# Kernel tuning notes

Measured on AMD Instinct MI355X. Metric: run time of the kernel, lower is better.

Reference implementation:

```python
"""Hybrid decoder trunk: 4 interleaved layers alternating two token mixers.

Layer i uses mixer (i mod 2): even layers use multi-head latent attention (MLA,
DeepSeek-V3 style: low-rank compressed q and kv, decoupled shared rotary key,
per-head QK RMS-norm, causal softmax). Odd layers use stick-breaking attention
(sigmoid break probabilities, log-space stick-breaking weights, strictly causal,
no positional encoding). Each layer is a single pre-RMSNorm sub-layer whose one
combined input projection also produces a SiLU gate of the branch width; the
gated branch output goes through one output projection and is added to the
residual stream.

Inputs:  x (BATCH, SEQ, D_MODEL) float32 plus per-layer weights stacked over the
         layers of each mixer type.
Output:  (BATCH, SEQ, D_MODEL).
"""
import jax, jax.numpy as jnp
from jax import lax

D_MODEL = 4096
BATCH = 4
SEQ = 2048
DEPTH = 4

N_MIXERS = 2
MLA_HEADS = 32
Q_LORA = 1024
KV_LORA = 512
NOPE_DIM = 128
ROPE_DIM = 64
V_DIM = 128
QK_DIM = NOPE_DIM + ROPE_DIM
MLA_WIDTH = MLA_HEADS * V_DIM
MLA_IN = Q_LORA + KV_LORA + ROPE_DIM + MLA_WIDTH
ROPE_THETA = 10000.0
SB_HEADS = 32
SB_DIM = 128
SB_WIDTH = SB_HEADS * SB_DIM
SB_IN = 4 * SB_WIDTH
Q_BLOCK = 128
EPS = 1e-6
N_MLA = (DEPTH + 1) // 2
N_SB = DEPTH // 2


def rms_norm(x, g):
    xf = x.astype(jnp.float32)
    y = xf * lax.rsqrt(jnp.mean(xf * xf, axis=-1, keepdims=True) + EPS)
    return (y * g.astype(jnp.float32)).astype(x.dtype)


def rope_tables(seq):
    inv = 1.0 / (ROPE_THETA ** (jnp.arange(0, ROPE_DIM, 2, dtype=jnp.float32) / ROPE_DIM))
    ang = jnp.arange(seq, dtype=jnp.float32)[:, None] * inv[None, :]
    return jnp.cos(ang), jnp.sin(ang)


def apply_rope(x, cos, sin):
    x1, x2 = jnp.split(x, 2, axis=-1)
    c = cos.astype(x.dtype)
    s = sin.astype(x.dtype)
    return jnp.concatenate([x1 * c - x2 * s, x1 * s + x2 * c], axis=-1)


def to_blocks(t):
    b, s, h, d = t.shape
    return jnp.moveaxis(t.reshape(b, s // Q_BLOCK, Q_BLOCK, h, d), 1, 0)


def from_blocks(t):
    nb, b, qb, h, d = t.shape
    return jnp.moveaxis(t, 0, 1).reshape(b, nb * qb, h * d)


def softmax_attend(q, k, v):
    """Causal softmax attention swept over 128-query blocks. q,k (B,S,H,QK), v (B,S,H,V)."""
    seq = q.shape[1]
    nb = seq // Q_BLOCK
    scale = QK_DIM ** -0.5
    kpos = jnp.arange(seq)

    def block(args):
        qblk, i = args
        qpos = i * Q_BLOCK + jnp.arange(Q_BLOCK)
        s = jnp.einsum('bqhd,bkhd->bhqk', qblk, k).astype(jnp.float32) * scale
        s = jnp.where(kpos[None, :] <= qpos[:, None], s, -jnp.inf)
        p = jax.nn.softmax(s, axis=-1).astype(v.dtype)
        return jnp.einsum('bhqk,bkhd->bqhd', p, v)

    out = lax.map(block, (to_blocks(q), jnp.arange(nb)))
    return from_blocks(out)


def stick_breaking_attend(q, k, v):
    """Strictly causal stick-breaking attention over 128-query blocks.
    A[t,s] = sigmoid(z_ts) * prod_{s<j<t} (1 - sigmoid(z_tj)), z = q.k/sqrt(d)."""
    seq = q.shape[1]
    nb = seq // Q_BLOCK
    scale = SB_DIM ** -0.5
    kpos = jnp.arange(seq)

    def block(args):
        qblk, i = args
        qpos = i * Q_BLOCK + jnp.arange(Q_BLOCK)
        z = jnp.einsum('bqhd,bkhd->bhqk', qblk, k).astype(jnp.float32) * scale
        mask = kpos[None, :] < qpos[:, None]
        log_beta = jax.nn.log_sigmoid(z)
        log_1m = jnp.where(mask, jax.nn.log_sigmoid(-z), 0.0)
        suffix = lax.cumsum(log_1m, axis=3, reverse=True) - log_1m
        w = jnp.where(mask, jnp.exp(log_beta + suffix), 0.0).astype(v.dtype)
        return jnp.einsum('bhqk,bkhd->bqhd', w, v)

    out = lax.map(block, (to_blocks(q), jnp.arange(nb)))
    return from_blocks(out)


def mla_layer(x, norm_g, w_in, q_a_g, w_qb, kv_a_g, w_kvb, q_norm_g, k_norm_g, w_out, cos, sin):
    b, s, _ = x.shape
    h = rms_norm(x, norm_g)
    proj = h @ w_in
    q_lat, kv_lat, k_pe, gate = jnp.split(
        proj, [Q_LORA, Q_LORA + KV_LORA, Q_LORA + KV_LORA + ROPE_DIM], axis=-1)
    q = (rms_norm(q_lat, q_a_g) @ w_qb).reshape(b, s, MLA_HEADS, QK_DIM)
    kv = (rms_norm(kv_lat, kv_a_g) @ w_kvb).reshape(b, s, MLA_HEADS, NOPE_DIM + V_DIM)
    k_nope, v = jnp.split(kv, [NOPE_DIM], axis=-1)
    k_pe_h = jnp.broadcast_to(k_pe[:, :, None, :], (b, s, MLA_HEADS, ROPE_DIM))
    k = jnp.concatenate([k_nope, k_pe_h], axis=-1)
    q = rms_norm(q, q_norm_g)
    k = rms_norm(k, k_norm_g)
    c, sn = cos[:, None, :], sin[:, None, :]
    q = jnp.concatenate([q[..., :NOPE_DIM], apply_rope(q[..., NOPE_DIM:], c, sn)], axis=-1)
    k = jnp.concatenate([k[..., :NOPE_DIM], apply_rope(k[..., NOPE_DIM:], c, sn)], axis=-1)
    o = softmax_attend(q, k, v)
    return x + (o * jax.nn.silu(gate)) @ w_out


def sb_layer(x, norm_g, w_in, w_out):
    b, s, _ = x.shape
    h = rms_norm(x, norm_g)
    q, k, v, gate = jnp.split(h @ w_in, 4, axis=-1)
    q = q.reshape(b, s, SB_HEADS, SB_DIM)
    k = k.reshape(b, s, SB_HEADS, SB_DIM)
    v = v.reshape(b, s, SB_HEADS, SB_DIM)
    o = stick_breaking_attend(q, k, v)
    return x + (o * jax.nn.silu(gate)) @ w_out


def setup_inputs(seed: int = 0) -> dict:
    key = jax.random.key(seed)
    ks = jax.random.split(key, 16)

    def w(k, shape, fan_in):
        return jax.random.normal(k, shape, jnp.float32) * (fan_in ** -0.5)

    def gain(k, shape):
        return 1.0 + 0.02 * jax.random.normal(k, shape, jnp.float32)

    return {
        "x": jax.random.normal(ks[0], (BATCH, SEQ, D_MODEL), jnp.float32),
        "mla_norm_g": gain(ks[1], (N_MLA, D_MODEL)),
        "mla_w_in": w(ks[2], (N_MLA, D_MODEL, MLA_IN), D_MODEL),
        "mla_q_a_g": gain(ks[3], (N_MLA, Q_LORA)),
        "mla_w_qb": w(ks[4], (N_MLA, Q_LORA, MLA_HEADS * QK_DIM), Q_LORA),
        "mla_kv_a_g": gain(ks[5], (N_MLA, KV_LORA)),
        "mla_w_kvb": w(ks[6], (N_MLA, KV_LORA, MLA_HEADS * (NOPE_DIM + V_DIM)), KV_LORA),
        "mla_q_norm_g": gain(ks[7], (N_MLA, QK_DIM)),
        "mla_k_norm_g": gain(ks[8], (N_MLA, QK_DIM)),
        "mla_w_out": w(ks[9], (N_MLA, MLA_WIDTH, D_MODEL), MLA_WIDTH),
        "sb_norm_g": gain(ks[10], (N_SB, D_MODEL)),
        "sb_w_in": w(ks[11], (N_SB, D_MODEL, SB_IN), D_MODEL),
        "sb_w_out": w(ks[12], (N_SB, SB_WIDTH, D_MODEL), SB_WIDTH),
    }


def reference(x, mla_norm_g, mla_w_in, mla_q_a_g, mla_w_qb, mla_kv_a_g, mla_w_kvb,
              mla_q_norm_g, mla_k_norm_g, mla_w_out, sb_norm_g, sb_w_in, sb_w_out):
    cos, sin = rope_tables(x.shape[1])
    h = x
    for i in range(DEPTH):
        j = i // N_MIXERS
        if i % N_MIXERS == 0:
            h = mla_layer(h, mla_norm_g[j], mla_w_in[j], mla_q_a_g[j], mla_w_qb[j],
                          mla_kv_a_g[j], mla_w_kvb[j], mla_q_norm_g[j], mla_k_norm_g[j],
                          mla_w_out[j], cos, sin)
        else:
            h = sb_layer(h, sb_norm_g[j], sb_w_in[j], sb_w_out[j])
    return h
```

## Files before the change

kernel.hip:

```cpp
#include <hip/hip_runtime.h>
#include <cstdio>
#include <cstdint>
namespace pg8 {
#define PG8_LAS __attribute__((address_space(3)))
typedef unsigned short bf16_t;
typedef short bf16x8 __attribute__((ext_vector_type(8)));
typedef float f32x4 __attribute__((ext_vector_type(4)));
typedef unsigned u32x4 __attribute__((ext_vector_type(4)));
constexpr int BM = 256, BK = 64, HALF = 128, HTB = HALF * BK * 2  , STAGE_BYTES = 8 * HTB, NXCD = 8, WGM = 8;

__host__ __device__ __forceinline__ int lds_byte(int r, int c) { const int st = (r >> 4) * 2 + (c >> 5), rr = r & 15, cc = c & 31, ob = rr * 64 + cc * 2; return st * 1024 + (ob ^ (((ob >> 9) & 1) << 5)); }
__host__ __device__ __forceinline__ void stage_rc(int b, int& R, int& C) { const int st = b / 1024, sb = b % 1024, swz = sb ^ (((sb >> 9) & 1) << 5); R = (st >> 1) * 16 + swz / 64; C = (st & 1) * 32 + (swz % 64) / 2; }
__host__ __device__ __forceinline__ int perm32(int rho) { const int n = rho >> 4, i = rho & 15; return 8 * (i >> 2) + 4 * n + (i & 3); }

struct Unit { int pm, pn; };
struct Gemm { const bf16_t* A; const bf16_t* Bt; int M, N, K, lda; };

struct StaticOrder {
    int nM, nN, nwg, G, c;
    __host__ __device__ void init(int M, int N, int G_, int c_) { nM = M / BM; nN = N / BM; nwg = nM * nN; G = G_; c = c_; }
    __host__ __device__ bool next(int i, Unit& u) const {
        const long L = (long)i * G + c; if (L >= nwg) return false;
        int wgid = (int)L; { const int q = nwg / NXCD, r = nwg % NXCD, xcd = wgid % NXCD, off = wgid / NXCD; wgid = (xcd < r ? xcd * (q + 1) : r * (q + 1) + (xcd - r) * q) + off; }
        const int nig = WGM * nN, gid = wgid / nig, fm = gid * WGM, gsz = (nM - fm) < WGM ? (nM - fm) : WGM;
        u.pm = fm + ((wgid % nig) % gsz); u.pn = (wgid % nig) / gsz; return true;
    }
    __device__ __forceinline__ void a_ready(const Unit&) const {}
    __device__ __forceinline__ void done(const Unit&) const {}
};

__device__ __forceinline__ unsigned cvt_pk_bf16(float lo, float hi) { unsigned r; asm volatile("v_cvt_pk_bf16_f32 %0, %1, %2" : "=v"(r) : "v"(lo), "v"(hi)); return r; }
struct EpiBf16 {
    static constexpr bool PERM = true, AFTER_DRAIN = false;
    bf16_t* O; int ldc;
    __device__ __forceinline__ void operator()(const f32x4 (&acc)[2][2][4][2], const Unit& u, int wr, int wc, int fr, int fq) const {
        const int row0 = u.pm * BM + wr * 64 + fr; const int col0 = u.pn * BM + wc * 32 + 8 * fq;
#pragma unroll
        for (int ai = 0; ai < 2; ++ai)
#pragma unroll
            for (int m = 0; m < 4; ++m) { bf16_t* rowp = O + (size_t)(row0 + ai * HALF + m * 16) * ldc + col0;
#pragma unroll
                for (int bj = 0; bj < 2; ++bj) { const f32x4 v0 = acc[ai][bj][m][0], v1 = acc[ai][bj][m][1];
                    u32x4 w; w.x = cvt_pk_bf16(v0[0], v0[1]); w.y = cvt_pk_bf16(v0[2], v0[3]); w.z = cvt_pk_bf16(v1[0], v1[1]); w.w = cvt_pk_bf16(v1[2], v1[3]);
                    *(u32x4*)(rowp + bj * HALF) = w; } }
    }
};
struct EpiResF32 {
    static constexpr bool PERM = true, AFTER_DRAIN = false;
    const float* base; float* out; int ldc;
    __device__ __forceinline__ void operator()(const f32x4 (&acc)[2][2][4][2], const Unit& u, int wr, int wc, int fr, int fq) const {
        const int row0 = u.pm * BM + wr * 64 + fr; const int col0 = u.pn * BM + wc * 32 + 8 * fq;
#pragma unroll
        for (int ai = 0; ai < 2; ++ai)
#pragma unroll
            for (int m = 0; m < 4; ++m) { const size_t off = (size_t)(row0 + ai * HALF + m * 16) * ldc + col0;
#pragma unroll
                for (int bj = 0; bj < 2; ++bj) {
                    const f32x4 b0 = *(const f32x4*)(base + off + bj * HALF), b1 = *(const f32x4*)(base + off + bj * HALF + 4);
                    *(f32x4*)(out + off + bj * HALF) = b0 + acc[ai][bj][m][0]; *(f32x4*)(out + off + bj * HALF + 4) = b1 + acc[ai][bj][m][1]; } }
    }
};

constexpr float SS_FIX = 1048576.f, SS_UNFIX = 1.f / 1048576.f;
__device__ __forceinline__ float rstd_of(const unsigned long long* ss, int row, float inv_n) { return 1.f / sqrtf((float)ss[row] * (SS_UNFIX * inv_n) + 1e-6f); }
__device__ __forceinline__ void ss_add(unsigned long long* ss, int row, float part, int fq) {
    part += __shfl_xor(part, 16); part += __shfl_xor(part, 32);
    if (fq == 0) atomicAdd(ss + row, (unsigned long long)(part * SS_FIX));
}
template <int SSMODE> struct EpiBf16S {
    static constexpr bool PERM = true, AFTER_DRAIN = false;
    bf16_t* O; int ldc; const unsigned long long* ss_in; float inv_n; unsigned long long* ss1; unsigned long long* ss2;
    __device__ __forceinline__ void operator()(const f32x4 (&acc)[2][2][4][2], const Unit& u, int wr, int wc, int fr, int fq) const {
        const int row0 = u.pm * BM + wr * 64 + fr; const int col0 = u.pn * BM + wc * 32 + 8 * fq;
#pragma unroll
        for (int ai = 0; ai < 2; ++ai)
#pragma unroll
            for (int m = 0; m < 4; ++m) { const int row = row0 + ai * HALF + m * 16; const float rs = rstd_of(ss_in, row, inv_n); bf16_t* rowp = O + (size_t)row * ldc + col0; float part = 0.f;
#pragma unroll
                for (int bj = 0; bj < 2; ++bj) { const f32x4 v0 = acc[ai][bj][m][0] * rs, v1 = acc[ai][bj][m][1] * rs;
                    if (SSMODE == 1) part += (v0[0] * v0[0] + v0[1] * v0[1]) + (v0[2] * v0[2] + v0[3] * v0[3]) + (v1[0] * v1[0] + v1[1] * v1[1]) + (v1[2] * v1[2] + v1[3] * v1[3]);
                    u32x4 w; w.x = cvt_pk_bf16(v0[0], v0[1]); w.y = cvt_pk_bf16(v0[2], v0[3]); w.z = cvt_pk_bf16(v1[0], v1[1]); w.w = cvt_pk_bf16(v1[2], v1[3]);
                    *(u32x4*)(rowp + bj * HALF) = w; }
                if (SSMODE == 1) { if (u.pn < 6) ss_add(u.pn < 4 ? ss1 : ss2, row, part, fq); } }
    }
};
struct EpiResF32X {
    static constexpr bool PERM = true, AFTER_DRAIN = false;
    const float* base; float* out; int ldc; bf16_t* xb; unsigned long long* ss;
    __device__ __forceinline__ void operator()(const f32x4 (&acc)[2][2][4][2], const Unit& u, int wr, int wc, int fr, int fq) const {
        const int row0 = u.pm * BM + wr * 64 + fr; const int col0 = u.pn * BM + wc * 32 + 8 * fq;
#pragma unroll
        for (int ai = 0; ai < 2; ++ai)
#pragma unroll
            for (int m = 0; m < 4; ++m) { const int row = row0 + ai * HALF + m * 16; const size_t off = (size_t)row * ldc + col0; float part = 0.f;
#pragma unroll
                for (int bj = 0; bj < 2; ++bj) {
                    const f32x4 b0 = *(const f32x4*)(base + off + bj * HALF), b1 = *(const f32x4*)(base + off + bj * HALF + 4);
                    const f32x4 o0 = b0 + acc[ai][bj][m][0], o1 = b1 + acc[ai][bj][m][1];
                    *(f32x4*)(out + off + bj * HALF) = o0; *(f32x4*)(out + off + bj * HALF + 4) = o1;
                    if (xb) { part += (o0[0] * o0[0] + o0[1] * o0[1]) + (o0[2] * o0[2] + o0[3] * o0[3]) + (o1[0] * o1[0] + o1[1] * o1[1]) + (o1[2] * o1[2] + o1[3] * o1[3]);
                        u32x4 w; w.x = cvt_pk_bf16(o0[0], o0[1]); w.y = cvt_pk_bf16(o0[2], o0[3]); w.z = cvt_pk_bf16(o1[0], o1[1]); w.w = cvt_pk_bf16(o1[2], o1[3]);
                        *(u32x4*)(xb + off + bj * HALF) = w; } }
                if (xb) ss_add(ss, row, part, fq); }
    }
};

template <class Epi, class Sched, bool ALIGN_EPI = false, bool SP2 = false>
__device__ __forceinline__ void gemm_phase(PG8_LAS unsigned char* lds, const Gemm g, const Sched& S, const Epi& E) {
    int tid_l = threadIdx.x; asm volatile("" : "+v"(tid_l));
    const int tid = tid_l, wid = __builtin_amdgcn_readfirstlane(tid >> 6), lane = tid & 63, wr = wid >> 2, wc = wid & 3, fr = lane & 15, fq = lane >> 4;
    const int K = g.K, nt = K / BK;
    unsigned voffA[2], voffB[2];
#pragma unroll
    for (int i = 0; i < 2; ++i) { int R, C; stage_rc(tid * 16 + i * 8192, R, C); const int Rb = Epi::PERM ? ((R & ~31) + perm32(R & 31)) : R;
        voffA[i] = (unsigned)(R * g.lda + C) * 2u; voffB[i] = (unsigned)(Rb * K + C) * 2u; }
    const size_t kstep = (size_t)(BK * 2);
    const size_t hstep = (size_t)HALF * K * 2;
    const size_t tstep = 2 * hstep;
    const size_t hstepA = (size_t)HALF * g.lda * 2, tstepA = 2 * hstepA;
    const unsigned ldsw = (unsigned)wid * 1024u;
    const int aoff = lds_byte(wr * 64 + fr, fq * 8), boff = lds_byte(wc * 32 + fr, fq * 8);
#define PG8_SA(b, h) (((b) * 2 + (h)) * HTB)
#define PG8_SB(b, h) ((4 + (b) * 2 + (h)) * HTB)
#define PG8_STAGE(bufoff, gbase, voff) do { _Pragma("unroll") for (int _i = 0; _i < 2; ++_i) \
        __builtin_amdgcn_global_load_lds((const unsigned*)((const char*)(gbase) + (voff)[_i]), (PG8_LAS unsigned*)(lds + (bufoff) + ldsw + _i * 8192), 16, 0, 0); } while (0)
#define PG8_LDA(dst, b, h) do { _Pragma("unroll") for (int m = 0; m < 4; ++m) _Pragma("unroll") for (int k = 0; k < 2; ++k) dst[m][k] = *(const PG8_LAS bf16x8*)(lds + PG8_SA(b, h) + aoff + m * 2048 + k * 1024); } while (0)
#define PG8_LDB(dst, b, h) do { _Pragma("unroll") for (int n = 0; n < 2; ++n) _Pragma("unroll") for (int k = 0; k < 2; ++k) dst[n][k] = *(const PG8_LAS bf16x8*)(lds + PG8_SB(b, h) + boff + n * 2048 + k * 1024); } while (0)
#define PG8_MMA(ai, bj, At, Bt) do { __builtin_amdgcn_s_setprio(1); _Pragma("unroll") for (int m = 0; m < 4; ++m) _Pragma("unroll") for (int n = 0; n < 2; ++n) _Pragma("unroll") for (int k = 0; k < 2; ++k) \
        acc[ai][bj][m][n] = __builtin_amdgcn_mfma_f32_16x16x32_bf16(Bt[n][k], At[m][k], acc[ai][bj][m][n], 0, 0, 0); __builtin_amdgcn_s_setprio(0); } while (0)
#define PG8_WAIT_V(n) asm volatile("s_waitcnt vmcnt(" #n ")" ::: "memory")
#define PG8_WAIT_L(n) asm volatile("s_waitcnt lgkmcnt(" #n ")" ::: "memory")
#define PG8_BAR __builtin_amdgcn_s_barrier()
#define PG8_SCHED __builtin_amdgcn_sched_barrier(0)
    Unit cur, nxt; int ui = 0;
    if (!S.next(0, cur)) return;
    f32x4 acc[2][2][4][2];
#pragma unroll
    for (int a = 0; a < 2; ++a)
#pragma unroll
        for (int b = 0; b < 2; ++b)
#pragma unroll
            for (int m = 0; m < 4; ++m)
#pragma unroll
                for (int n = 0; n < 2; ++n) acc[a][b][m][n] = (f32x4){0.f, 0.f, 0.f, 0.f};
    bf16x8 At[4][2], B0[2][2], B1[2][2];
    const char* cA = (const char*)g.A + (size_t)cur.pm * tstepA; const char* cB = (const char*)g.Bt + (size_t)cur.pn * tstep;
    S.a_ready(cur);
    if constexpr (SP2) {
        PG8_STAGE(PG8_SB(0, 0), cB, voffB); PG8_STAGE(PG8_SB(0, 1), cB + hstep, voffB); PG8_STAGE(PG8_SA(0, 0), cA, voffA); PG8_STAGE(PG8_SA(0, 1), cA + hstepA, voffA);
        if (wr == 1) PG8_BAR;
        PG8_WAIT_V(2); PG8_BAR;
        PG8_STAGE(PG8_SB(1, 0), cB + kstep, voffB); PG8_STAGE(PG8_SA(1, 0), cA + kstep, voffA); PG8_STAGE(PG8_SB(1, 1), cB + hstep + kstep, voffB);
        PG8_WAIT_V(6); PG8_BAR;
    } else {
        PG8_STAGE(PG8_SB(0, 0), cB, voffB); PG8_STAGE(PG8_SA(0, 0), cA, voffA); PG8_STAGE(PG8_SB(0, 1), cB + hstep, voffB); PG8_STAGE(PG8_SA(0, 1), cA + hstepA, voffA);
        if (wr == 1) PG8_BAR;
        PG8_WAIT_V(4); PG8_BAR;
        PG8_STAGE(PG8_SB(1, 0), cB + kstep, voffB); PG8_STAGE(PG8_SA(1, 0), cA + kstep, voffA); PG8_STAGE(PG8_SB(1, 1), cB + hstep + kstep, voffB);
        PG8_WAIT_V(6); PG8_BAR;
    }
    for (;;) {
        const bool has_next = S.next(ui + 1, nxt);
        const char* nA = has_next ? (const char*)g.A + (size_t)nxt.pm * tstepA : cA; const char* nB = has_next ? (const char*)g.Bt + (size_t)nxt.pn * tstep : cB;
        for (int t = 0; t < nt; t += 2) {
            const bool last = (t == nt - 2);
            const char* a1 = cA + (size_t)(t + 1) * kstep;
            const char* a2 = last ? nA : cA + (size_t)(t + 2) * kstep; const char* b2 = last ? nB : cB + (size_t)(t + 2) * kstep;
            const char* a3 = a2 + kstep; const char* b3 = b2 + kstep;
            if (last && has_next) S.a_ready(nxt);
            if constexpr (SP2) {
            PG8_LDB(B0, 0, 0); PG8_LDB(B1, 0, 1); PG8_SCHED; PG8_LDA(At, 0, 0); PG8_STAGE(PG8_SA(1, 1), a1 + hstepA, voffA);
            PG8_WAIT_V(8); PG8_WAIT_L(0); PG8_BAR; PG8_MMA(0, 0, At, B0); PG8_MMA(0, 1, At, B1); PG8_BAR; PG8_SCHED;
            PG8_LDA(At, 0, 1); PG8_STAGE(PG8_SB(0, 0), b2, voffB); PG8_STAGE(PG8_SB(0, 1), b2 + hstep, voffB); PG8_STAGE(PG8_SA(0, 0), a2, voffA);
            PG8_WAIT_V(8); PG8_WAIT_L(0); PG8_BAR; PG8_MMA(1, 0, At, B0); PG8_MMA(1, 1, At, B1); PG8_BAR; PG8_SCHED;
            PG8_LDB(B0, 1, 0); PG8_LDB(B1, 1, 1); PG8_SCHED; PG8_LDA(At, 1, 0); PG8_STAGE(PG8_SA(0, 1), a2 + hstepA, voffA);
            PG8_WAIT_V(8); PG8_WAIT_L(0); PG8_BAR; PG8_MMA(0, 0, At, B0); PG8_MMA(0, 1, At, B1); PG8_BAR; PG8_SCHED;
            PG8_LDA(At, 1, 1); PG8_STAGE(PG8_SB(1, 0), b3, voffB); PG8_STAGE(PG8_SB(1, 1), b3 + hstep, voffB); PG8_STAGE(PG8_SA(1, 0), a3, voffA);
            PG8_WAIT_V(8); PG8_WAIT_L(0); PG8_BAR; PG8_MMA(1, 0, At, B0); PG8_MMA(1, 1, At, B1); PG8_BAR; PG8_SCHED;
            } else {
            PG8_LDB(B0, 0, 0); PG8_SCHED; PG8_LDA(At, 0, 0); PG8_STAGE(PG8_SA(1, 1), a1 + hstepA, voffA);
            PG8_WAIT_L(8); PG8_BAR; PG8_WAIT_L(0); PG8_MMA(0, 0, At, B0); PG8_BAR; PG8_SCHED;
            PG8_LDB(B1, 0, 1); PG8_STAGE(PG8_SB(0, 0), b2, voffB);
            PG8_BAR; PG8_WAIT_L(0); PG8_MMA(0, 1, At, B1); PG8_BAR;
            PG8_LDA(At, 0, 1); PG8_STAGE(PG8_SA(0, 0), a2, voffA);
            PG8_BAR; PG8_WAIT_L(0); PG8_MMA(1, 0, At, B0); PG8_BAR; PG8_SCHED;
            PG8_STAGE(PG8_SB(0, 1), b2 + hstep, voffB);
            PG8_WAIT_V(6); PG8_BAR; PG8_MMA(1, 1, At, B1); PG8_BAR;
            PG8_LDB(B0, 1, 0); PG8_SCHED; PG8_LDA(At, 1, 0); PG8_STAGE(PG8_SA(0, 1), a2 + hstepA, voffA);
            PG8_WAIT_L(8); PG8_BAR; PG8_WAIT_L(0); PG8_MMA(0, 0, At, B0); PG8_BAR; PG8_SCHED;
            PG8_LDB(B1, 1, 1); PG8_STAGE(PG8_SB(1, 0), b3, voffB);
            PG8_BAR; PG8_WAIT_L(0); PG8_MMA(0, 1, At, B1); PG8_BAR;
            PG8_LDA(At, 1, 1); PG8_STAGE(PG8_SA(1, 0), a3, voffA);
            PG8_BAR; PG8_WAIT_L(0); PG8_MMA(1, 0, At, B0); PG8_BAR; PG8_SCHED;
            PG8_STAGE(PG8_SB(1, 1), b3 + hstep, voffB);
            PG8_WAIT_V(6); PG8_BAR; PG8_MMA(1, 1, At, B1); PG8_BAR;
            }
        }
        if constexpr (ALIGN_EPI) { if (wr == 0) PG8_BAR; }
        if constexpr (!Epi::AFTER_DRAIN) { E(acc, cur, wr, wc, fr, fq); S.done(cur); }
        if (!has_next) break;
#pragma unroll
        for (int a = 0; a < 2; ++a)
#pragma unroll
            for (int b = 0; b < 2; ++b)
#pragma unroll
                for (int m = 0; m < 4; ++m)
#pragma unroll
                    for (int n = 0; n < 2; ++n) acc[a][b][m][n] = (f32x4){0.f, 0.f, 0.f, 0.f};
        cur = nxt; cA = nA; cB = nB; ++ui;
        if constexpr (ALIGN_EPI) { if (wr == 1) PG8_BAR; }
    }
    PG8_WAIT_V(0);
    if constexpr (!ALIGN_EPI) { if (wr == 0) PG8_BAR; }
    PG8_BAR;
    if constexpr (Epi::AFTER_DRAIN) { E.fused(acc, cur, wr, wc, fr, fq, lds, wid, lane); S.done(cur); }
#undef PG8_SA
#undef PG8_SB
#undef PG8_STAGE
#undef PG8_LDA
#undef PG8_LDB
#undef PG8_MMA
#undef PG8_WAIT_V
#undef PG8_WAIT_L
#undef PG8_BAR
#undef PG8_SCHED
}
}
#ifndef PG8_SP2
#define PG8_SP2 true
#endif
#ifndef PG8_ALIGN
#define PG8_ALIGN true
#endif

constexpr int NWAVES = 8;
#ifndef MK_ONE_LAUNCH
#define MK_ONE_LAUNCH 1
#endif
#ifndef FAST_ATTN_MLA
#define FAST_ATTN_MLA 1
#endif
#ifndef FAST_ATTN_SB
#define FAST_ATTN_SB 1
#endif

#define PROBE_NREP 1
#define REP_P0 1
#define REP_THIN 1
#define REP_ATT0 1
#define REP_ATT1 1
#define REP_G1 1
#define REP_G3 1
#define REP_G8 1
constexpr int M = 8192, DM = 4096, SEQ = 2048, NH = 32;
constexpr int MLA_IN = 5696, MLA_INP = 5888, QL = 1024, KVL = 512, QKD = 192, NQ = NH * QKD, NKV = NH * 256;
constexpr int C_KVLAT = 1024, C_KPE = 1536, C_GATE = 1600;
constexpr int SB_IN = 16384, C_SBK = 4096, C_SBV = 8192, C_SBG = 12288;
constexpr float EPS = 1e-6f;
constexpr float Q_SCALE_MLA = 0.07216878364870323f * 1.4426950408889634f;
constexpr float Q_SCALE_SB = 0.08838834764831845f * 1.4426950408889634f;
constexpr int N_PHASES = 17;

constexpr size_t MiB = 1u << 20;
constexpr size_t WS_CTL = 0, CTL_ZERO_BYTES = 1 * MiB;
constexpr size_t WS_ROPE = 1 * MiB;
constexpr size_t WS_W = 2 * MiB, W_LAYER = 258 * MiB;
constexpr size_t W_IN_MLA = 0, W_QB = 46 * MiB, W_KVB = 58 * MiB, W_OUT_MLA = 66 * MiB, W_IN_SB = 98 * MiB, W_OUT_SB = 226 * MiB;
constexpr size_t WS_ACT = WS_W + 2 * W_LAYER;
constexpr size_t A_XN = WS_ACT, A_PROJ = WS_ACT + 64 * MiB, A_QN = WS_ACT + 320 * MiB, A_KVN = WS_ACT + 336 * MiB, A_QRAW = WS_ACT + 344 * MiB,
                 A_KVRAW = WS_ACT + 440 * MiB, A_Q = WS_ACT + 568 * MiB, A_K = WS_ACT + 664 * MiB, A_OG = WS_ACT + 760 * MiB, WS_END = WS_ACT + 824 * MiB;
constexpr int CW_TMO = 0, CW_BAR = 4096;
constexpr size_t WS_SS = 64 * 1024, SS_BYTES = 64 * 1024;

constexpr int RING_OFF = 0, RING_BYTES = 131072;
constexpr int LDSCTL_OFF = RING_BYTES, MISC_OFF = LDSCTL_OFF + 320;
constexpr int LDS_BYTES = 147456;

#define GAS __attribute__((address_space(1)))
#define LAS __attribute__((address_space(3)))
typedef unsigned short bf16;
typedef unsigned v4u __attribute__((ext_vector_type(4)));
typedef unsigned v2u __attribute__((ext_vector_type(2)));
typedef float f32x4 __attribute__((ext_vector_type(4)));
typedef GAS unsigned gu32;
#define RLX_AGENT __ATOMIC_RELAXED, __HIP_MEMORY_SCOPE_AGENT
#define LDS_WAIT() asm volatile("s_waitcnt lgkmcnt(0)" ::: "memory")
__device__ __forceinline__ float bf_lo(unsigned w) { return __uint_as_float(w << 16); }
__device__ __forceinline__ float bf_hi(unsigned w) { return __uint_as_float(w & 0xffff0000u); }
__device__ __forceinline__ unsigned pk2(float lo, float hi) { return pg8::cvt_pk_bf16(lo, hi); }
__device__ __forceinline__ void unpack8(v4u w, float (&f)[8]) { f[0] = bf_lo(w.x); f[1] = bf_hi(w.x); f[2] = bf_lo(w.y); f[3] = bf_hi(w.y); f[4] = bf_lo(w.z); f[5] = bf_hi(w.z); f[6] = bf_lo(w.w); f[7] = bf_hi(w.w); }
__device__ __forceinline__ v4u pack8(const float (&f)[8]) { v4u w; w.x = pk2(f[0], f[1]); w.y = pk2(f[2], f[3]); w.z = pk2(f[4], f[5]); w.w = pk2(f[6], f[7]); return w; }

#define XB_TMO      128
#define XB_XCNT(j)  (256  + 64 * (j))
#define XB_XSUB(j)  (1280 + 64 * (j))
#define XB_XGEN(j)  (2304 + 64 * (j))
#define XB_TOP      3328
#define XB_TOPGEN   3392
#define XCD_BAR_WORDS 3456
#define XB_SPIN_CAP (1u << 18)

__device__ __forceinline__ unsigned xb_ld(unsigned* p)              { return __hip_atomic_load(p, __ATOMIC_RELAXED, __HIP_MEMORY_SCOPE_AGENT); }
__device__ __forceinline__ unsigned xb_add(unsigned* p, unsigned v) { return __hip_atomic_fetch_add(p, v, __ATOMIC_RELAXED, __HIP_MEMORY_SCOPE_AGENT); }
__device__ __forceinline__ unsigned xb_xcc_id() { return (unsigned)__builtin_amdgcn_s_getreg((3 << 11) | 20) & 0xFu; }
#define XB_SPIN(cond, bar) do { unsigned _sp = 0; while (cond) { __builtin_amdgcn_s_sleep(1); \
    if ((++_sp & 255u) == 0u) { if (xb_ld(&(bar)[XB_TMO])) break; if (_sp > XB_SPIN_CAP) { atomicAdd(&(bar)[XB_TMO], 1u); break; } } } } while (0)

struct XcdBarrier {
    unsigned* bar; unsigned x;
    volatile LAS unsigned* st;
};

__device__ __forceinline__ XcdBarrier xcd_barrier_post(unsigned* bar, volatile LAS unsigned* st) {
    XcdBarrier b; b.bar = bar; b.x = xb_xcc_id(); b.st = st;
    if (threadIdx.x == 0) (void)xb_add(&bar[XB_XCNT(b.x)], 1u);
    return b;
}
__device__ __forceinline__ void xcd_barrier_complete(unsigned* bar, unsigned x, unsigned& nloc, unsigned& nx) {
    const unsigned G = gridDim.x * gridDim.y * gridDim.z;
    unsigned sum, cnt, mine, sp = 0u;
    for (;;) {
        sum = 0u; cnt = 0u; mine = 0u;
#pragma unroll
        for (unsigned j = 0; j < 16; ++j) { const unsigned c = xb_ld(&bar[XB_XCNT(j)]); sum += c; cnt += (c > 0u) ? 1u : 0u; mine = (j == x) ? c : mine; }
        if (sum == G) break;
        __builtin_amdgcn_s_sleep(1);
        if ((++sp & 255u) == 0u) { if (xb_ld(&bar[XB_TMO])) break; if (sp > XB_SPIN_CAP) { atomicAdd(&bar[XB_TMO], 1u); break; } }
    }
    nloc = mine > 0u ? mine : 1u; nx = cnt > 0u ? cnt : 1u;
}

__device__ __forceinline__ void xcd_barrier(const XcdBarrier& b) {
    asm volatile("s_waitcnt vmcnt(0)" ::: "memory");
    __syncthreads();
    if (threadIdx.x == 0) {
        unsigned* bar = b.bar;
        __builtin_amdgcn_s_waitcnt(0);
        unsigned nloc = b.st[0], nx = b.st[1];
        if (nloc == 0u) { xcd_barrier_complete(bar, b.x, nloc, nx); b.st[0] = nloc; b.st[1] = nx; }
        const unsigned old = xb_add(&bar[XB_XSUB(b.x)], 1u);
        const unsigned gen = old / nloc;
        if (old + 1u == (gen + 1u) * nloc) {
            __builtin_amdgcn_fence(__ATOMIC_RELEASE, "agent");
            asm volatile("s_waitcnt vmcnt(0)" ::: "memory");
            const unsigned og = xb_add(&bar[XB_TOP], 1u);
            const unsigned tg = og / nx;
            if (og + 1u == (tg + 1u) * nx) xb_add(&bar[XB_TOPGEN], 1u);
            else XB_SPIN(xb_ld(&bar[XB_TOPGEN]) == tg, bar);
            __builtin_amdgcn_fence(__ATOMIC_ACQUIRE, "agent");
            xb_add(&bar[XB_XGEN(b.x)], 1u);
            asm volatile("s_waitcnt vmcnt(0)" ::: "memory");
        } else {
            XB_SPIN(xb_ld(&bar[XB_XGEN(b.x)]) == gen, bar);
            __builtin_amdgcn_fence(__ATOMIC_ACQUIRE, "agent");
            asm volatile("s_waitcnt vmcnt(0)" ::: "memory");
        }
    }
    __syncthreads();
}

#define LAUNDER_V(x) asm volatile("" : "+v"(x))
__device__ __forceinline__ float wave_sum(float v) {
#pragma unroll
    for (int o = 1; o < 64; o <<= 1) v += __shfl_xor(v, o);
    return v;
}
__device__ __forceinline__ void p0_transpose_item(const float* W, int K, int N, bf16* WT, LAS float* scr, int item, int lane, int nscale, float scale, const float* kg) {
    const int nblk = N / 64, kb = item / nblk, nb = item % nblk, k0 = 64 * kb, n0 = 64 * nb;
    const int rr = lane >> 4, c4 = (lane & 15) * 4;
    f32x4 v[16];
#pragma unroll
    for (int i = 0; i < 16; ++i) v[i] = *(const GAS f32x4*)(W + (size_t)(k0 + 4 * i + rr) * N + n0 + c4);
#pragma unroll
    for (int i = 0; i < 16; ++i) { const int k = 4 * i + rr; *(LAS f32x4*)(scr + k * 64 + (c4 ^ ((k >> 3) * 4))) = v[i]; }
    LDS_WAIT(); asm volatile("" ::: "memory");
    const int c = lane & 7, nl = lane >> 3;
    f32x4 ga = (f32x4){1.f, 1.f, 1.f, 1.f}, gb = ga;
    if (kg) { ga = *(const GAS f32x4*)(kg + k0 + 8 * c); gb = *(const GAS f32x4*)(kg + k0 + 8 * c + 4); }
#pragma unroll
    for (int j = 0; j < 8; ++j) { const int n = nl + 8 * j; const LAS float* s = scr + (8 * c) * 64 + (n ^ (4 * c));
        const float sc = (n0 + n) < nscale ? scale : 1.f;
        v4u o; o.x = pk2(s[0 * 64] * (sc * ga.x), s[1 * 64] * (sc * ga.y)); o.y = pk2(s[2 * 64] * (sc * ga.z), s[3 * 64] * (sc * ga.w)); o.z = pk2(s[4 * 64] * (sc * gb.x), s[5 * 64] * (sc * gb.y)); o.w = pk2(s[6 * 64] * (sc * gb.z), s[7 * 64] * (sc * gb.w));
        *(GAS v4u*)(WT + (size_t)(n0 + n) * K + k0 + 8 * c) = o; }
    LDS_WAIT(); asm volatile("" ::: "memory");
}
__device__ __forceinline__ void p0_transpose(const float* W, int K, int N, bf16* WT, LAS float* scr, int gw, int NGW, int lane, const float* kg = nullptr, int nscale = 0, float scale = 1.f) {
    LAUNDER_V(lane);
    const int items = (K / 64) * (N / 64);
    for (int it = gw; it < items; it += NGW) p0_transpose_item(W, K, N, WT, scr, it, lane, nscale, scale, kg);
}
__device__ __forceinline__ void x_to_bf16_rows(const float* x, bf16* xb, unsigned long long* ss, int gw, int NGW, int lane) {
    LAUNDER_V(lane);
    for (int m = 2 * gw; m < M; m += 2 * NGW) {
        const GAS f32x4* xr = (const GAS f32x4*)(x + (size_t)m * DM) + lane;
        f32x4 v[16], w[16]; float s = 0.f, t = 0.f;
#pragma unroll
        for (int j = 0; j < 16; ++j) { v[j] = xr[64 * j]; w[j] = xr[DM / 4 + 64 * j]; }
#pragma unroll
        for (int j = 0; j < 16; ++j) { s += (v[j].x * v[j].x + v[j].y * v[j].y) + (v[j].z * v[j].z + v[j].w * v[j].w); t += (w[j].x * w[j].x + w[j].y * w[j].y) + (w[j].z * w[j].z + w[j].w * w[j].w); }
#pragma unroll
        for (int o = 1; o < 64; o <<= 1) { s += __shfl_xor(s, o); t += __shfl_xor(t, o); }
        if (lane == 0) { ss[m] = (unsigned long long)(s * pg8::SS_FIX); ss[m + 1] = (unsigned long long)(t * pg8::SS_FIX); }
        GAS v2u* o8 = (GAS v2u*)(xb + (size_t)m * DM) + lane;
#pragma unroll
        for (int j = 0; j < 16; ++j) { v2u o, q; o.x = pk2(v[j].x, v[j].y); o.y = pk2(v[j].z, v[j].w); o8[64 * j] = o; q.x = pk2(w[j].x, w[j].y); q.y = pk2(w[j].z, w[j].w); o8[DM / 4 + 64 * j] = q; }
    }
}
__device__ __forceinline__ void prep_half_head(const v4u (&w)[12], const LAS float* gl, int half, const float* cs, const float* sn, bf16* dst) {
    float ss = 0.f;
#pragma unroll
    for (int c = 0; c < 12; ++c) { float f[8]; unpack8(w[c], f);
#pragma unroll
        for (int e = 0; e < 8; ++e) ss += f[e] * f[e]; }
    ss += __shfl_xor(ss, 1);
    const float r = 1.f / sqrtf(ss * (1.f / QKD) + EPS);
    const LAS float* g = gl + half * 96;
#pragma unroll
    for (int c = 0; c < 4; ++c) { float f[8]; unpack8(w[c], f); const f32x4 ga = *(const LAS f32x4*)(g + c * 8), gb = *(const LAS f32x4*)(g + c * 8 + 4);
        f[0] *= r * ga.x; f[1] *= r * ga.y; f[2] *= r * ga.z; f[3] *= r * ga.w; f[4] *= r * gb.x; f[5] *= r * gb.y; f[6] *= r * gb.z; f[7] *= r * gb.w;
        *(GAS v4u*)(dst + c * 8) = pack8(f); }
#pragma unroll
    for (int c = 0; c < 4; ++c) { float a[8], b[8], o1[8], o2[8]; unpack8(w[4 + c], a); unpack8(w[8 + c], b);
        const f32x4 ga0 = *(const LAS f32x4*)(g + 32 + c * 8), ga1 = *(const LAS f32x4*)(g + 32 + c * 8 + 4), gb0 = *(const LAS f32x4*)(g + 64 + c * 8), gb1 = *(const LAS f32x4*)(g + 64 + c * 8 + 4);
        const float gA[8] = {ga0.x, ga0.y, ga0.z, ga0.w, ga1.x, ga1.y, ga1.z, ga1.w}, gB[8] = {gb0.x, gb0.y, gb0.z, gb0.w, gb1.x, gb1.y, gb1.z, gb1.w};
#pragma unroll
        for (int e = 0; e < 8; ++e) { const float x1 = a[e] * r * gA[e], x2 = b[e] * r * gB[e]; const float cc = half ? cs[c * 8 + e] : 1.f, s_ = half ? sn[c * 8 + e] : 0.f;
            o1[e] = x1 * cc - x2 * s_; o2[e] = x1 * s_ + x2 * cc; }
        *(GAS v4u*)(dst + (4 + c) * 8) = pack8(o1); *(GAS v4u*)(dst + (8 + c) * 8) = pack8(o2); }
}
__device__ __forceinline__ void prep_qk(const bf16* qraw, const bf16* kvraw, const bf16* proj, const float* gq, const float* gk, const float* ropec, const float* ropes, bf16* Qo, bf16* Ko,
                                        LAS float* gl, int gw, int NGW, int tid) {
    LAUNDER_V(tid);
    if (tid < QKD) { gl[tid] = gq[tid] * Q_SCALE_MLA; gl[QKD + tid] = gk[tid]; }
    __syncthreads();
    const int lane = tid & 63, h = lane >> 1, half = lane & 1;
    for (int m = gw; m < M; m += NGW) {
        const int pos = m & (SEQ - 1);
        const float* cs = ropec + pos * 32; const float* sn = ropes + pos * 32;
        v4u qw[12], kw[12];
        const bf16* qsrc = qraw + (size_t)m * NQ + h * QKD + half * 96;
        const bf16* ksrc = kvraw + (size_t)m * NKV + h * 256 + half * 96;
        const bf16* psrc = proj + (size_t)m * MLA_INP + C_KPE;
#pragma unroll
        for (int c = 0; c < 12; ++c) qw[c] = *(const GAS v4u*)(qsrc + c * 8);
#pragma unroll
        for (int c = 0; c < 12; ++c) kw[c] = (half == 0 || c < 4) ? *(const GAS v4u*)(ksrc + c * 8) : *(const GAS v4u*)(psrc + (c - 4) * 8);
        prep_half_head(qw, gl, half, cs, sn, Qo + (size_t)m * NQ + h * QKD + half * 96);
        prep_half_head(kw, gl + QKD, half, cs, sn, Ko + (size_t)m * NQ + h * QKD + half * 96);
    }
    __syncthreads();
}

template <int MODE>
__device__ __forceinline__ void naive_attn(LAS unsigned char* lds, const bf16* Qp, int qpitch, int qhs, const bf16* Kp, int kpitch, int khs, const bf16* Vp, int vpitch, int vhs,
                                           const bf16* Gp, int gpitch, bf16* Op, int G, int bid, int tid) {
    LAUNDER_V(tid);
    constexpr int DQK = MODE == 0 ? 192 : 128, DP = DQK / 8, KCH = DQK / 8;
    LAS float* Ks = (LAS float*)lds; LAS float* Vs = Ks + 64 * DQK;
    const int r = tid >> 3, c = tid & 7;
    for (int item = bid; item < 128 * 16; item += G) {
        const int bh = item >> 4, pp = item & 15, b = bh >> 5, h = bh & 31;
        for (int pass = 0; pass < 2; ++pass) {
            const int qb = pass ? 31 - pp : pp, t = qb * 64 + r; const size_t mrow = (size_t)b * SEQ + t;
            float q[DP];
#pragma unroll
            for (int j = 0; j < DP / 8; ++j) { float f[8]; unpack8(*(const GAS v4u*)(Qp + mrow * qpitch + h * qhs + c * DP + j * 8), f);
#pragma unroll
                for (int e = 0; e < 8; ++e) q[j * 8 + e] = f[e]; }
            float acc[16];
#pragma unroll
            for (int j = 0; j < 16; ++j) acc[j] = 0.f;
            float m_run = -__builtin_inff(), l = 0.f, suffix = 0.f;
            for (int ti = 0; ti <= qb; ++ti) {
                const int kt = MODE == 0 ? ti : qb - ti;
                __syncthreads();
#pragma unroll
                for (int i2 = 0; i2 < KCH * 64 / 512; ++i2) { const int ch = tid + 512 * i2, key = ch / KCH, cc = ch % KCH; float f[8];
                    unpack8(*(const GAS v4u*)(Kp + ((size_t)b * SEQ + kt * 64 + key) * kpitch + h * khs + cc * 8), f);
                    *(LAS f32x4*)(Ks + key * DQK + cc * 8) = (f32x4){f[0], f[1], f[2], f[3]}; *(LAS f32x4*)(Ks + key * DQK + cc * 8 + 4) = (f32x4){f[4], f[5], f[6], f[7]}; }
#pragma unroll
                for (int i2 = 0; i2 < 2; ++i2) { const int ch = tid + 512 * i2, key = ch >> 4, cc = ch & 15; float f[8];
                    unpack8(*(const GAS v4u*)(Vp + ((size_t)b * SEQ + kt * 64 + key) * vpitch + h * vhs + cc * 8), f);
                    *(LAS f32x4*)(Vs + key * 128 + cc * 8) = (f32x4){f[0], f[1], f[2], f[3]}; *(LAS f32x4*)(Vs + key * 128 + cc * 8 + 4) = (f32x4){f[4], f[5], f[6], f[7]}; }
                __syncthreads();
                for (int kki = 0; kki < 64; ++kki) {
                    const int kk = MODE == 0 ? kki : 63 - kki, s = kt * 64 + kk;
                    float dot = 0.f;
#pragma unroll
                    for (int j = 0; j < DP / 4; ++j) { const f32x4 kv = *(const LAS f32x4*)(Ks + kk * DQK + c * DP + j * 4); dot += q[j * 4] * kv.x + q[j * 4 + 1] * kv.y + q[j * 4 + 2] * kv.z + q[j * 4 + 3] * kv.w; }
                    dot += __shfl_xor(dot, 1); dot += __shfl_xor(dot, 2); dot += __shfl_xor(dot, 4);
                    float vv[16];
#pragma unroll
                    for (int j = 0; j < 4; ++j) { const f32x4 x = *(const LAS f32x4*)(Vs + kk * 128 + c * 16 + j * 4); vv[j * 4] = x.x; vv[j * 4 + 1] = x.y; vv[j * 4 + 2] = x.z; vv[j * 4 + 3] = x.w; }
                    if (MODE == 0) {
                        if (s <= t) { const float mn = fmaxf(m_run, dot), a = exp2f(m_run - mn), p = exp2f(dot - mn); l = l * a + p; m_run = mn;
#pragma unroll
                            for (int j = 0; j < 16; ++j) acc[j] = acc[j] * a + p * vv[j]; }
                    } else {
                        if (s < t) { const float z = dot * 0.6931471805599453f, lb = fminf(z, 0.f) - log1pf(expf(-fabsf(z))), w = expf(lb + suffix); suffix += lb - z;
#pragma unroll
                            for (int j = 0; j < 16; ++j) acc[j] += w * vv[j]; }
                    }
                }
            }
            const float inv = MODE == 0 ? 1.f / l : 1.f;
#pragma unroll
            for (int j = 0; j < 2; ++j) { float g[8], o[8]; unpack8(*(const GAS v4u*)(Gp + mrow * gpitch + h * 128 + c * 16 + j * 8), g);
#pragma unroll
                for (int e = 0; e < 8; ++e) o[e] = acc[j * 8 + e] * inv * g[e] / (1.f + expf(-g[e]));
                *(GAS v4u*)(Op + mrow * DM + h * 128 + c * 16 + j * 8) = pack8(o); }
        }
    }
    __syncthreads();
}


namespace fa {
typedef short bf16x8 __attribute__((ext_vector_type(8)));
typedef short s16x4 __attribute__((ext_vector_type(4)));
typedef float f32x16 __attribute__((ext_vector_type(16)));
#define FA_SBAR() __builtin_amdgcn_sched_barrier(0)
constexpr int SHM_V = 16384;
__device__ __forceinline__ int v_st(int k, int c) { const int kk = (k & ~0xC) | ((k & 4) << 1) | ((k & 8) >> 1); return ((kk >> 3) * 4 + (c >> 5)) * 512 + ((kk & 7) * 32 + (c & 31)) * 2; }
__device__ __forceinline__ int v_rd_base(int lane) { return ((lane & 3) << 3) | (((lane >> 2) & 3) << 6) | (((lane >> 4) & 1) << 5) | (((lane >> 5) & 1) << 8); }
__device__ __forceinline__ unsigned cvtpk(float lo, float hi) { unsigned r; asm volatile("v_cvt_pk_bf16_f32 %0, %1, %2" : "=v"(r) : "v"(lo), "v"(hi)); return r; }
__device__ __forceinline__ bf16x8 pack8p(const f32x16& p, int b) { v4u w = {cvtpk(p[b + 0], p[b + 1]), cvtpk(p[b + 2], p[b + 3]), cvtpk(p[b + 4], p[b + 5]), cvtpk(p[b + 6], p[b + 7])}; return __builtin_bit_cast(bf16x8, w); }
__device__ __forceinline__ float ex2(float x) { return __builtin_amdgcn_exp2f(x); }
__device__ __forceinline__ float lg2(float x) { return __builtin_amdgcn_logf(x); }

template <int MODE>
__device__ __forceinline__ void attn_phase(LAS unsigned char* lds, const bf16* Qp, int qpitch, int qhs, const bf16* Kp, int kpitch, int khs, const bf16* Vp, int vpitch, int vhs,
                                           const bf16* Gp, int gpitch, bf16* Op, int G, int vcu, LAS unsigned* ecnt) {
    constexpr int DQK = MODE == 0 ? 192 : 128, ND = DQK / 16, NDR = ND, KPITCH = DQK * 2, SHM_K = 64 * KPITCH, KP = SHM_K / 8192, VOFF = 3 * SHM_K, VR = MODE == 0 ? 3 : 4, QROFF = VOFF + VR * SHM_V;
    constexpr bool STAG = MODE == 1;
    int tid_l = threadIdx.x; asm volatile("" : "+v"(tid_l));
    const int tid = tid_l, wid = __builtin_amdgcn_readfirstlane(tid >> 6), lane = tid & 63, r32 = lane & 31, hi = lane >> 5;
    const bool late = STAG && wid >= 4;
    unsigned koff[KP], voff[2];
#pragma unroll
    for (int i = 0; i < KP; ++i) { const int L = (wid * KP + i) * 1024 + lane * 16, v = L / KPITCH, sb = L % KPITCH;
        const int swz = MODE == 0 ? (((v >> 1) & 7) << 4) : ((v & 15) << 4), cb = sb ^ swz, vi = v & 31;
        const int key = (v & 32) + (vi & 3) + 4 * (vi >> 3) + 16 * ((vi >> 2) & 1);
        koff[i] = (unsigned)(key * kpitch + (cb >> 1)); }
#pragma unroll
    for (int i = 0; i < 2; ++i) { const int L = (wid * 2 + i) * 1024 + lane * 16, sub = L >> 9, within = L & 511, kk = (sub >> 2) * 8 + (within >> 6);
        const int u = (kk & ~0xC) | ((kk & 4) << 1) | ((kk & 8) >> 1);
        const int key = (u & ~0x18) | ((u & 8) << 1) | ((u & 16) >> 1);
        const int c = (sub & 3) * 32 + ((within & 63) >> 4) * 8;
        voff[i] = (unsigned)(key * vpitch + c); }
    const int kswz = MODE == 0 ? (((r32 >> 1) & 7) << 4) : ((r32 & 15) << 4);
    const int krow = r32 * KPITCH;
    const int vb0 = (int)(uintptr_t)lds + VOFF + v_rd_base(lane);
    LAS unsigned char* qrl = lds + QROFF + wid * 4096 + lane * 16;
    const float NEG_INF = -__builtin_inff();
    constexpr float SB_CUT = -160.f;
    int un = 0;
    if (MODE == 1) { if (tid < 64) ecnt[tid] = 0u; asm volatile("s_waitcnt lgkmcnt(0)\n\ts_barrier" ::: "memory"); }

    for (int item = vcu; item < 512; item += G) {
        const int bh = item >> 2, pp = item & 3, b = bh >> 5, h = bh & 31;
        const bf16* Kh = Kp + (size_t)b * SEQ * kpitch + h * khs; const bf16* Vh = Vp + (size_t)b * SEQ * vpitch + h * vhs;
        for (int pass = 0; pass < 2; ++pass) {
            const int qb = pass ? pp : 7 - pp, qlo = qb * 256 + wid * 32, NT = 4 * (qb + 1), jmax = (qlo + 31) >> 6;
            const size_t mrow = (size_t)b * SEQ + qlo + r32;
            bf16x8 qr[NDR];
#pragma unroll
            for (int d0 = 0; d0 < NDR; ++d0) qr[d0] = *(const bf16x8*)(Qp + mrow * qpitch + h * qhs + d0 * 16 + hi * 8);
            if (MODE == 0) {
#pragma unroll
                for (int d0 = NDR; d0 < ND; ++d0) *(LAS bf16x8*)(qrl + (d0 - NDR) * 1024) = *(const bf16x8*)(Qp + mrow * qpitch + h * qhs + d0 * 16 + hi * 8);
            }
            f32x16 o[4];
#pragma unroll
            for (int d0 = 0; d0 < 4; ++d0) o[d0] = f32x16{};
            float m_reg = -1e30f, l_reg = 0.f, carry = 0.f; bool wdone = false, pend = false;
            bf16x8 pa0, pa1, pa2, pa3;
            LAS unsigned* ebank = ecnt + (un & 1) * 32;
#define FA_DMA(j, kbuf, vbuf) do { const bf16* kb_ = Kh + (size_t)(j) * 64 * kpitch; const bf16* vb_ = Vh + (size_t)(j) * 64 * vpitch; \
            _Pragma("unroll") for (int i_ = 0; i_ < KP; ++i_) __builtin_amdgcn_global_load_lds((const unsigned*)(kb_ + koff[i_]), (LAS unsigned*)(lds + (kbuf) * SHM_K + (wid * KP + i_) * 1024), 16, 0, 0); \
            _Pragma("unroll") for (int i_ = 0; i_ < 2; ++i_) __builtin_amdgcn_global_load_lds((const unsigned*)(vb_ + voff[i_]), (LAS unsigned*)(lds + VOFF + (vbuf) * SHM_V + (wid * 2 + i_) * 1024), 16, 0, 0); } while (0)
#define FA_WAITBAR() asm volatile("s_waitcnt vmcnt(0) lgkmcnt(0)\n\ts_barrier" ::: "memory")
#define FA_WAITBAR1() asm volatile("s_waitcnt vmcnt(%0) lgkmcnt(0)\n\ts_barrier" :: "i"(KP + 2) : "memory")
#define FA_TRRD(dst, off) asm volatile("ds_read_b64_tr_b16 %0, %1 offset:%2" : "=&v"(dst) : "v"(vbase), "i"(off) : "memory")
#define FA_PV_D0(d0) do { s16x4 l0, l1, l2, l3, h0, h1, h2, h3; constexpr int b_ = (d0) * 512; \
            FA_TRRD(l0, b_); FA_TRRD(h0, b_ + 2048); FA_TRRD(l1, b_ + 4096); FA_TRRD(h1, b_ + 6144); FA_TRRD(l2, b_ + 8192); FA_TRRD(h2, b_ + 10240); FA_TRRD(l3, b_ + 12288); FA_TRRD(h3, b_ + 14336); \
            asm volatile("s_waitcnt lgkmcnt(0)" ::: "memory"); FA_SBAR(); \
            o[d0] = __builtin_amdgcn_mfma_f32_32x32x16_bf16((bf16x8){l0[0], l0[1], l0[2], l0[3], h0[0], h0[1], h0[2], h0[3]}, pa0, o[d0], 0, 0, 0); \
            o[d0] = __builtin_amdgcn_mfma_f32_32x32x16_bf16((bf16x8){l1[0], l1[1], l1[2], l1[3], h1[0], h1[1], h1[2], h1[3]}, pa1, o[d0], 0, 0, 0); \
            o[d0] = __builtin_amdgcn_mfma_f32_32x32x16_bf16((bf16x8){l2[0], l2[1], l2[2], l2[3], h2[0], h2[1], h2[2], h2[3]}, pa2, o[d0], 0, 0, 0); \
            o[d0] = __builtin_amdgcn_mfma_f32_32x32x16_bf16((bf16x8){l3[0], l3[1], l3[2], l3[3], h3[0], h3[1], h3[2], h3[3]}, pa3, o[d0], 0, 0, 0); } while (0)
#define FA_PV(vbuf) do { const int vbase = vb0 + (vbuf) * SHM_V; FA_PV_D0(0); FA_PV_D0(1); FA_PV_D0(2); FA_PV_D0(3); } while (0)

            FA_DMA(MODE == 0 ? 0 : NT - 1, 0, 0);
            FA_DMA(MODE == 0 ? 1 : NT - 2, 1, 1);
            FA_WAITBAR1();
            if (MODE == 1) { if (tid < 32) ecnt[((un + 1) & 1) * 32 + tid] = 0u; ++un; }
            int vbuf = 0, kbuf = 0;
            for (int t = 0; t < NT; ++t) {
                const int j = MODE == 0 ? t : NT - 1 - t, vnext = vbuf == VR - 1 ? 0 : vbuf + 1, vprev = vbuf == 0 ? VR - 1 : vbuf - 1, knext = kbuf == 2 ? 0 : kbuf + 1;
                if (t + 2 < NT) { const int jn = MODE == 0 ? t + 2 : NT - 3 - t; const int k2 = knext == 2 ? 0 : knext + 1, v2 = vnext == VR - 1 ? 0 : vnext + 1; FA_DMA(jn, k2, v2); }
                if (late && pend) { FA_PV(vprev); pend = false; }
                if (j <= jmax && !(MODE == 1 && wdone)) {
                    f32x16 p0 = f32x16{}, p1 = f32x16{};
                    const LAS unsigned char* kt_ = lds + kbuf * SHM_K + krow;
#pragma unroll
                    for (int d0 = 0; d0 < ND; ++d0) { const int cb = d0 * 32 + hi * 16; const LAS unsigned char* a = kt_ + (cb ^ kswz);
                        const bf16x8 k0 = *(const LAS bf16x8*)a, k1 = *(const LAS bf16x8*)(a + 32 * KPITCH);
                        const bf16x8 qf = d0 < NDR ? qr[d0 < NDR ? d0 : 0] : *(const LAS bf16x8*)(qrl + (d0 - NDR) * 1024);
                        p0 = __builtin_amdgcn_mfma_f32_32x32x16_bf16(k0, qf, p0, 0, 0, 0); p1 = __builtin_amdgcn_mfma_f32_32x32x16_bf16(k1, qf, p1, 0, 0, 0); }
                    const int kb = j * 64, dq = qlo + r32 - kb - 16 * hi;
                    if (MODE == 0) {
                        if (kb + 63 > qlo) {
#pragma unroll
                            for (int r = 0; r < 16; ++r) { if (r > dq) p0[r] = NEG_INF; if (r + 32 > dq) p1[r] = NEG_INF; } }
                        float pmax = p0[0];
#pragma unroll
                        for (int r = 1; r < 16; ++r) pmax = fmaxf(pmax, p0[r]);
#pragma unroll
                        for (int r = 0; r < 16; ++r) pmax = fmaxf(pmax, p1[r]);
                        { auto rr = __builtin_amdgcn_permlane32_swap(__float_as_uint(pmax), __float_as_uint(pmax), false, false); pmax = fmaxf(__uint_as_float(rr[0]), __uint_as_float(rr[1])); }
                        if (!__all(pmax - m_reg <= 11.5f)) { const float mn = fmaxf(m_reg, pmax), alpha = ex2(m_reg - mn); m_reg = mn; l_reg *= alpha;
#pragma unroll
                            for (int d0 = 0; d0 < 4; ++d0)
#pragma unroll
                                for (int r = 0; r < 16; ++r) o[d0][r] *= alpha; }
                        float ps = 0.f;
#pragma unroll
                        for (int r = 0; r < 16; ++r) { p0[r] = ex2(p0[r] - m_reg); p1[r] = ex2(p1[r] - m_reg); ps += p0[r] + p1[r]; }
                        l_reg += ps;
                    } else {
                        f32x16 e0, e1;
#pragma unroll
                        for (int r = 0; r < 16; ++r) { const float t0 = p0[r], t1 = p1[r];
                            const float b0 = fminf(t0, 0.f) - lg2(1.f + ex2(-fabsf(t0))), b1 = fminf(t1, 0.f) - lg2(1.f + ex2(-fabsf(t1)));
                            p0[r] = b0; e0[r] = b0 - t0; p1[r] = b1; e1[r] = b1 - t1; }
                        if (kb + 63 >= qlo) {
#pragma unroll
                            for (int r = 0; r < 16; ++r) { if (r >= dq) { p0[r] = NEG_INF; e0[r] = 0.f; } if (r + 32 >= dq) { p1[r] = NEG_INF; e1[r] = 0.f; } } }
                        float s0 = 0.f, s1 = 0.f;
#pragma unroll
                        for (int r = 15; r >= 0; --r) { const float x0 = e0[r], x1 = e1[r]; e0[r] = s0; e1[r] = s1; s0 += x0; s1 += x1; }
                        const auto r1 = __builtin_amdgcn_permlane32_swap(__float_as_uint(s0), __float_as_uint(s1), false, false);
                        const auto r2 = __builtin_amdgcn_permlane32_swap(__float_as_uint(s1), __float_as_uint(s0), false, false);
                        const float ps0 = __uint_as_float(hi ? r2[0] : r1[1]), ps1 = __uint_as_float(hi ? r1[0] : r2[1]);
                        const float off1 = carry + (hi ? 0.f : ps1), off0 = carry + s1 + ps1 + (hi ? 0.f : ps0);
                        carry += (s0 + s1) + (ps0 + ps1);
#pragma unroll
                        for (int r = 0; r < 16; ++r) { p0[r] = ex2(p0[r] + (e0[r] + off0)); p1[r] = ex2(p1[r] + (e1[r] + off1)); }
                        if (__all(carry < SB_CUT)) wdone = true;
                    }
                    pa0 = pack8p(p0, 0); pa1 = pack8p(p0, 8); pa2 = pack8p(p1, 0); pa3 = pack8p(p1, 8);
                    if (late) pend = true; else FA_PV(vbuf);
                }
                if (MODE == 1 && wdone && lane == 0) __hip_atomic_fetch_add(ebank + t, 1u, __ATOMIC_RELAXED, __HIP_MEMORY_SCOPE_WORKGROUP);
                if (t + 2 < NT) FA_WAITBAR1(); else FA_WAITBAR();
                if (MODE == 1) { if (*(volatile LAS unsigned*)(ebank + t) == 8u) { vbuf = vnext; break; } }
                vbuf = vnext; kbuf = knext;
            }
            if (late && pend) { const int vprev = vbuf == 0 ? VR - 1 : vbuf - 1; FA_PV(vprev); pend = false; }
            float inv = 1.f;
            if (MODE == 0) { auto rr = __builtin_amdgcn_permlane32_swap(__float_as_uint(l_reg), __float_as_uint(l_reg), false, false); inv = 1.f / (__uint_as_float(rr[0]) + __uint_as_float(rr[1])); }
            int lane_e = lane; asm volatile("" : "+v"(lane_e));
            const size_t mrow_e = (size_t)b * SEQ + qlo + (lane_e & 31);
            const bf16* grow = Gp + mrow_e * gpitch + h * 128 + 4 * (lane_e >> 5); bf16* orow = Op + mrow_e * DM + h * 128 + 4 * (lane_e >> 5);
#pragma unroll
            for (int d0 = 0; d0 < 4; ++d0)
#pragma unroll
                for (int g4 = 0; g4 < 4; ++g4) { const v2u gw2 = *(const GAS v2u*)(grow + d0 * 32 + g4 * 8);
                    const float g0 = bf_lo(gw2.x), g1 = bf_hi(gw2.x), g2 = bf_lo(gw2.y), g3 = bf_hi(gw2.y);
                    const float y0 = o[d0][g4 * 4 + 0] * inv * g0 * __builtin_amdgcn_rcpf(1.f + ex2(-1.4426950408889634f * g0)), y1 = o[d0][g4 * 4 + 1] * inv * g1 * __builtin_amdgcn_rcpf(1.f + ex2(-1.4426950408889634f * g1));
                    const float y2 = o[d0][g4 * 4 + 2] * inv * g2 * __builtin_amdgcn_rcpf(1.f + ex2(-1.4426950408889634f * g2)), y3 = o[d0][g4 * 4 + 3] * inv * g3 * __builtin_amdgcn_rcpf(1.f + ex2(-1.4426950408889634f * g3));
                    v2u w; w.x = cvtpk(y0, y1); w.y = cvtpk(y2, y3); *(GAS v2u*)(orow + d0 * 32 + g4 * 8) = w; }
            asm volatile("s_waitcnt lgkmcnt(0)\n\ts_barrier" ::: "memory");
        }
    }
#undef FA_DMA
#undef FA_WAITBAR
#undef FA_WAITBAR1
#undef FA_TRRD
#undef FA_PV_D0
#undef FA_PV
}
}
struct Args { const float* in[13]; float* out; unsigned char* ws; int ph_lo, ph_hi; };
__global__ void __launch_bounds__(NWAVES * 64, 2) hybrid_fwd(Args args) {
    extern __shared__ __attribute__((aligned(16))) unsigned char lds_raw[];
    LAS unsigned char* lds = (LAS unsigned char*)lds_raw;
    volatile LAS unsigned* MISC = (volatile LAS unsigned*)(lds + MISC_OFF);
    const int tid = threadIdx.x, lane = tid & 63, wave = __builtin_amdgcn_readfirstlane(tid >> 6);
    const int G = gridDim.x, bx = blockIdx.x;
    const int vcu = (G % 8 == 0) ? (bx % 8) * (G / 8) + bx / 8 : bx;
    const int gw = vcu * NWAVES + wave, NGW = G * NWAVES;
    unsigned char* ws = args.ws;
    gu32* ctl = (gu32*)(ws + WS_CTL);
    for (int u = tid; u < (LDS_BYTES - LDSCTL_OFF) / 4; u += NWAVES * 64) ((LAS unsigned*)(lds + LDSCTL_OFF))[u] = 0u;
    __syncthreads();
#if MK_ONE_LAUNCH
    XcdBarrier bar = xcd_barrier_post((unsigned*)(ctl + CW_BAR), MISC + 8);
#define GRID_BAR() xcd_barrier(bar)
#else
    (void)MISC; (void)ctl;
#define GRID_BAR() do { } while (0)
#endif
    const int lo = args.ph_lo, hi = args.ph_hi;
#define IN(k) (lo <= (k) && (k) < hi)
#define SEAM(k) do { if (IN(k) && IN((k) + 1)) GRID_BAR(); } while (0)
    const float* x_in = args.in[0]; float* out = args.out;
    float* ropec = (float*)(ws + WS_ROPE); float* ropes = ropec + SEQ * 32;
    bf16* XB = (bf16*)(ws + A_XN); bf16* PROJ = (bf16*)(ws + A_PROJ);
    bf16* QRAW = (bf16*)(ws + A_QRAW); bf16* KVRAW = (bf16*)(ws + A_KVRAW); bf16* Qb = (bf16*)(ws + A_Q); bf16* Kb = (bf16*)(ws + A_K); bf16* OG = (bf16*)(ws + A_OG);
    unsigned long long* SSX = (unsigned long long*)(ws + WS_SS);
    unsigned long long* SSQ = SSX + 4 * M; unsigned long long* SSKV = SSX + 6 * M;

    if (IN(0)) {
        LAS float* scr = (LAS float*)(lds + RING_OFF + wave * 16384);
        x_to_bf16_rows(x_in, XB, SSX, gw, NGW, lane);
        for (int j = 0; j < 2; ++j) {
            unsigned char* wl = ws + WS_W + (size_t)j * W_LAYER;
            p0_transpose(args.in[2] + (size_t)j * DM * MLA_IN, DM, MLA_IN, (bf16*)(wl + W_IN_MLA), scr, gw, NGW, lane, args.in[1] + (size_t)j * DM);
            p0_transpose(args.in[4] + (size_t)j * QL * NQ, QL, NQ, (bf16*)(wl + W_QB), scr, gw, NGW, lane, args.in[3] + (size_t)j * QL);
            p0_transpose(args.in[6] + (size_t)j * KVL * NKV, KVL, NKV, (bf16*)(wl + W_KVB), scr, gw, NGW, lane, args.in[5] + (size_t)j * KVL);
            p0_transpose(args.in[9] + (size_t)j * DM * DM, DM, DM, (bf16*)(wl + W_OUT_MLA), scr, gw, NGW, lane);
            p0_transpose(args.in[11] + (size_t)j * DM * SB_IN, DM, SB_IN, (bf16*)(wl + W_IN_SB), scr, gw, NGW, lane, args.in[10] + (size_t)j * DM, DM, Q_SCALE_SB);
            p0_transpose(args.in[12] + (size_t)j * DM * DM, DM, DM, (bf16*)(wl + W_OUT_SB), scr, gw, NGW, lane);
            GAS v4u* pad = (GAS v4u*)(wl + W_IN_MLA + (size_t)MLA_IN * DM * 2);
            for (int i = vcu * 512 + tid; i < (MLA_INP - MLA_IN) * DM * 2 / 16; i += G * 512) pad[i] = (v4u){0u, 0u, 0u, 0u};
        }
        for (int i = vcu * 512 + tid; i < SEQ * 32; i += G * 512) { const int pos = i >> 5, p = i & 31;
            const float inv = 1.0f / powf(10000.0f, (float)(2 * p) / 64.0f), ang = (float)pos * inv; ropec[i] = cosf(ang); ropes[i] = sinf(ang); }
    }
    SEAM(0);

    for (int L = 0; L < 2; ++L) {
        const int pb = 1 + 8 * L;
        unsigned char* wl = ws + WS_W + (size_t)L * W_LAYER;
        const float* xa = (L == 0) ? x_in : (const float*)out;
        if (IN(pb + 0)) { pg8::Gemm g{XB, (const bf16*)(wl + W_IN_MLA), M, MLA_INP, DM, DM}; pg8::StaticOrder S; S.init(M, MLA_INP, G, bx);
            pg8::EpiBf16S<1> E{PROJ, MLA_INP, SSX + (size_t)(2 * L) * M, 1.f / DM, SSQ + (size_t)L * M, SSKV + (size_t)L * M};
            pg8::gemm_phase<pg8::EpiBf16S<1>, pg8::StaticOrder, PG8_ALIGN, PG8_SP2>(lds + RING_OFF, g, S, E); }
        SEAM(pb + 0);
        if (IN(pb + 1)) {
            { pg8::Gemm g{PROJ, (const bf16*)(wl + W_QB), M, NQ, QL, MLA_INP}; pg8::StaticOrder S; S.init(M, NQ, G, bx);
              pg8::EpiBf16S<0> E{QRAW, NQ, SSQ + (size_t)L * M, 1.f / QL, nullptr, nullptr}; pg8::gemm_phase<pg8::EpiBf16S<0>, pg8::StaticOrder, PG8_ALIGN, PG8_SP2>(lds + RING_OFF, g, S, E); }
            { pg8::Gemm g{PROJ + C_KVLAT, (const bf16*)(wl + W_KVB), M, NKV, KVL, MLA_INP}; pg8::StaticOrder S; S.init(M, NKV, G, bx);
              pg8::EpiBf16S<0> E{KVRAW, NKV, SSKV + (size_t)L * M, 1.f / KVL, nullptr, nullptr}; pg8::gemm_phase<pg8::EpiBf16S<0>, pg8::StaticOrder, PG8_ALIGN, PG8_SP2>(lds + RING_OFF, g, S, E); }
        }
        SEAM(pb + 1);
        if (IN(pb + 2)) prep_qk(QRAW, KVRAW, PROJ, args.in[7] + (size_t)L * QKD, args.in[8] + (size_t)L * QKD, ropec, ropes, Qb, Kb, (LAS float*)(lds + RING_OFF), gw, NGW, tid);
        SEAM(pb + 2);
#if FAST_ATTN_MLA
        if (IN(pb + 3)) fa::attn_phase<0>(lds, Qb, NQ, QKD, Kb, NQ, QKD, KVRAW + 128, NKV, 256, PROJ + C_GATE, MLA_INP, OG, G, vcu, (LAS unsigned*)(lds + LDSCTL_OFF));
#else
        if (IN(pb + 3)) naive_attn<0>(lds, Qb, NQ, QKD, Kb, NQ, QKD, KVRAW + 128, NKV, 256, PROJ + C_GATE, MLA_INP, OG, G, bx, tid);
#endif
        SEAM(pb + 3);
        if (IN(pb + 4)) { pg8::Gemm g{OG, (const bf16*)(wl + W_OUT_MLA), M, DM, DM, DM}; pg8::StaticOrder S; S.init(M, DM, G, bx);
            pg8::EpiResF32X E{xa, out, DM, XB, SSX + (size_t)(2 * L + 1) * M}; pg8::gemm_phase<pg8::EpiResF32X, pg8::StaticOrder, PG8_ALIGN, PG8_SP2>(lds + RING_OFF, g, S, E); }
        SEAM(pb + 4);
        if (IN(pb + 5)) { pg8::Gemm g{XB, (const bf16*)(wl + W_IN_SB), M, SB_IN, DM, DM}; pg8::StaticOrder S; S.init(M, SB_IN, G, bx);
            pg8::EpiBf16S<0> E{PROJ, SB_IN, SSX + (size_t)(2 * L + 1) * M, 1.f / DM, nullptr, nullptr}; pg8::gemm_phase<pg8::EpiBf16S<0>, pg8::StaticOrder, PG8_ALIGN, PG8_SP2>(lds + RING_OFF, g, S, E); }
        SEAM(pb + 5);
#if FAST_ATTN_SB
        if (IN(pb + 6)) fa::attn_phase<1>(lds, PROJ, SB_IN, 128, PROJ + C_SBK, SB_IN, 128, PROJ + C_SBV, SB_IN, 128, PROJ + C_SBG, SB_IN, OG, G, vcu, (LAS unsigned*)(lds + LDSCTL_OFF));
#else
        if (IN(pb + 6)) naive_attn<1>(lds, PROJ, SB_IN, 128, PROJ + C_SBK, SB_IN, 128, PROJ + C_SBV, SB_IN, 128, PROJ + C_SBG, SB_IN, OG, G, bx, tid);
#endif
        SEAM(pb + 6);
        if (IN(pb + 7)) { pg8::Gemm g{OG, (const bf16*)(wl + W_OUT_SB), M, DM, DM, DM}; pg8::StaticOrder S; S.init(M, DM, G, bx);
            pg8::EpiResF32X E{out, out, DM, (L == 0) ? XB : (bf16*)nullptr, SSX + (size_t)2 * M}; pg8::gemm_phase<pg8::EpiResF32X, pg8::StaticOrder, PG8_ALIGN, PG8_SP2>(lds + RING_OFF, g, S, E); }
        SEAM(pb + 7);
    }
#undef IN
#undef SEAM
}

extern "C" void kernel_launch(void* const* d_in, const int* in_sizes, int n_in, void* d_out, int out_size, void* d_ws, size_t ws_size, hipStream_t stream) {
    static int grid = 0;
    if (grid == 0) {
        if (n_in != 13 || in_sizes[0] != M * DM || out_size != M * DM || ws_size < WS_END) { fprintf(stderr, "kernel_launch: unexpected shapes (n_in %d, in0 %d, out %d, ws %zu; need ws >= %zu); nothing launched\n", n_in, n_in > 0 ? in_sizes[0] : -1, out_size, ws_size, (size_t)WS_END); grid = -1; return; }
        int dev = 0, cus = 0, per_cu = 0;
        if (hipGetDevice(&dev) != hipSuccess || hipDeviceGetAttribute(&cus, hipDeviceAttributeMultiprocessorCount, dev) != hipSuccess) { fprintf(stderr, "kernel_launch: device query failed\n"); grid = -1; return; }
        if (hipFuncSetAttribute((const void*)hybrid_fwd, hipFuncAttributeMaxDynamicSharedMemorySize, LDS_BYTES) != hipSuccess) { fprintf(stderr, "kernel_launch: hipFuncSetAttribute failed\n"); grid = -1; return; }
        if (hipOccupancyMaxActiveBlocksPerMultiprocessor(&per_cu, (const void*)hybrid_fwd, NWAVES * 64, LDS_BYTES) != hipSuccess || per_cu < 1)
            fprintf(stderr, "kernel_launch: note: occupancy query reports %d workgroups per CU\n", per_cu);
        (void)hipGetLastError();
        grid = cus;
    }
    if (grid < 0) return;
    if (hipMemsetAsync((char*)d_ws + WS_CTL, 0, CTL_ZERO_BYTES, stream) != hipSuccess) { fprintf(stderr, "kernel_launch: memset failed\n"); return; }
    Args a{};
    for (int i = 0; i < 13; ++i) a.in[i] = (const float*)d_in[i];
    a.out = (float*)d_out; a.ws = (unsigned char*)d_ws;
#if MK_ONE_LAUNCH
    a.ph_lo = 0; a.ph_hi = N_PHASES;
    hipLaunchKernelGGL(hybrid_fwd, dim3(grid), dim3(NWAVES * 64), LDS_BYTES, stream, a);
#ifdef PROBE_PHASES
    { static const int probe_ph[] = {PROBE_PHASES};
      for (int r = 0; r < PROBE_NREP; ++r) for (int ph : probe_ph) { a.ph_lo = ph; a.ph_hi = ph + 1; hipLaunchKernelGGL(hybrid_fwd, dim3(grid), dim3(NWAVES * 64), LDS_BYTES, stream, a); } }
#endif
#else
    for (int ph = 0; ph < N_PHASES; ++ph) { a.ph_lo = ph; a.ph_hi = ph + 1; hipLaunchKernelGGL(hybrid_fwd, dim3(grid), dim3(NWAVES * 64), LDS_BYTES, stream, a); }
#endif
    const hipError_t le = hipPeekAtLastError();
    if (le != hipSuccess) fprintf(stderr, "kernel_launch: launch failed: %s\n", hipGetErrorName(le));
}
```

Baseline: 5.281 ms.

## Fuse MLA QK norm and rope prep into attention and KV GEMM epilogue

Removes the separate prep_qk phase, which wrote normalized and roped Q and K copies to global memory. The KV-up GEMM epilogue now emits per-tile partial sums of squares for the k-nope part. A small kpe_rows pass ropes the shared rotary key once per token instead of once per head. The attention phase then applies the q RMS-norm, the combined q and k gains, and the per-key k rstd on the fly from those statistics, using an LDS table of per-key scales. The attention pipeline is also restructured (fewer K/V ring buffers, FA_STEP macro, no staggered late waves). This saves a phase barrier and large HBM round-trips, at the cost of extra work inside attention and a changed pipeline depth.

```diff
diff --git a/kernel.hip b/kernel.hip
--- a/kernel.hip
+++ b/kernel.hip
@@ -102,6 +102,25 @@
                         u32x4 w; w.x = cvt_pk_bf16(o0[0], o0[1]); w.y = cvt_pk_bf16(o0[2], o0[3]); w.z = cvt_pk_bf16(o1[0], o1[1]); w.w = cvt_pk_bf16(o1[2], o1[3]);
                         *(u32x4*)(xb + off + bj * HALF) = w; } }
                 if (xb) ss_add(ss, row, part, fq); }
+    }
+};
+
+struct EpiKV {
+    static constexpr bool PERM = true, AFTER_DRAIN = false;
+    bf16_t* O; int ldc; const unsigned long long* ss_in; float inv_n; float* sskp;
+    __device__ __forceinline__ void operator()(const f32x4 (&acc)[2][2][4][2], const Unit& u, int wr, int wc, int fr, int fq) const {
+        const int row0 = u.pm * BM + wr * 64 + fr; const int col0 = u.pn * BM + wc * 32 + 8 * fq;
+#pragma unroll
+        for (int ai = 0; ai < 2; ++ai)
+#pragma unroll
+            for (int m = 0; m < 4; ++m) { const int row = row0 + ai * HALF + m * 16; const float rs = rstd_of(ss_in, row, inv_n); bf16_t* rowp = O + (size_t)row * ldc + col0; float part = 0.f;
+#pragma unroll
+                for (int bj = 0; bj < 2; ++bj) { const f32x4 v0 = acc[ai][bj][m][0] * rs, v1 = acc[ai][bj][m][1] * rs;
+                    if (bj == 0) part = (v0[0] * v0[0] + v0[1] * v0[1]) + (v0[2] * v0[2] + v0[3] * v0[3]) + (v1[0] * v1[0] + v1[1] * v1[1]) + (v1[2] * v1[2] + v1[3] * v1[3]);
+                    u32x4 w; w.x = cvt_pk_bf16(v0[0], v0[1]); w.y = cvt_pk_bf16(v0[2], v0[3]); w.z = cvt_pk_bf16(v1[0], v1[1]); w.w = cvt_pk_bf16(v1[2], v1[3]);
+                    *(u32x4*)(rowp + bj * HALF) = w; }
+                part += __shfl_xor(part, 16); part += __shfl_xor(part, 32);
+                if (fq == 0) sskp[((size_t)row * 32 + u.pn) * 4 + wc] = part; }
     }
 };
 
@@ -237,12 +256,6 @@
 #ifndef MK_ONE_LAUNCH
 #define MK_ONE_LAUNCH 1
 #endif
-#ifndef FAST_ATTN_MLA
-#define FAST_ATTN_MLA 1
-#endif
-#ifndef FAST_ATTN_SB
-#define FAST_ATTN_SB 1
-#endif
 
 #define PROBE_NREP 1
 #define REP_P0 1
@@ -259,7 +272,7 @@
 constexpr float EPS = 1e-6f;
 constexpr float Q_SCALE_MLA = 0.07216878364870323f * 1.4426950408889634f;
 constexpr float Q_SCALE_SB = 0.08838834764831845f * 1.4426950408889634f;
-constexpr int N_PHASES = 17;
+constexpr int N_PHASES = 15;
 
 constexpr size_t MiB = 1u << 20;
 constexpr size_t WS_CTL = 0, CTL_ZERO_BYTES = 1 * MiB;
@@ -268,7 +281,7 @@
 constexpr size_t W_IN_MLA = 0, W_QB = 46 * MiB, W_KVB = 58 * MiB, W_OUT_MLA = 66 * MiB, W_IN_SB = 98 * MiB, W_OUT_SB = 226 * MiB;
 constexpr size_t WS_ACT = WS_W + 2 * W_LAYER;
 constexpr size_t A_XN = WS_ACT, A_PROJ = WS_ACT + 64 * MiB, A_QN = WS_ACT + 320 * MiB, A_KVN = WS_ACT + 336 * MiB, A_QRAW = WS_ACT + 344 * MiB,
-                 A_KVRAW = WS_ACT + 440 * MiB, A_Q = WS_ACT + 568 * MiB, A_K = WS_ACT + 664 * MiB, A_OG = WS_ACT + 760 * MiB, WS_END = WS_ACT + 824 * MiB;
+                 A_KVRAW = WS_ACT + 440 * MiB, A_KPER = WS_ACT + 568 * MiB  , A_SSPE = WS_ACT + 570 * MiB  , A_SSKP = WS_ACT + 572 * MiB  , A_OG = WS_ACT + 760 * MiB, WS_END = WS_ACT + 824 * MiB;
 constexpr int CW_TMO = 0, CW_BAR = 4096;
 constexpr size_t WS_SS = 64 * 1024, SS_BYTES = 64 * 1024;
 
@@ -406,112 +419,25 @@
         for (int j = 0; j < 16; ++j) { v2u o, q; o.x = pk2(v[j].x, v[j].y); o.y = pk2(v[j].z, v[j].w); o8[64 * j] = o; q.x = pk2(w[j].x, w[j].y); q.y = pk2(w[j].z, w[j].w); o8[DM / 4 + 64 * j] = q; }
     }
 }
-__device__ __forceinline__ void prep_half_head(const v4u (&w)[12], const LAS float* gl, int half, const float* cs, const float* sn, bf16* dst) {
-    float ss = 0.f;
-#pragma unroll
-    for (int c = 0; c < 12; ++c) { float f[8]; unpack8(w[c], f);
-#pragma unroll
-        for (int e = 0; e < 8; ++e) ss += f[e] * f[e]; }
-    ss += __shfl_xor(ss, 1);
-    const float r = 1.f / sqrtf(ss * (1.f / QKD) + EPS);
-    const LAS float* g = gl + half * 96;
-#pragma unroll
-    for (int c = 0; c < 4; ++c) { float f[8]; unpack8(w[c], f); const f32x4 ga = *(const LAS f32x4*)(g + c * 8), gb = *(const LAS f32x4*)(g + c * 8 + 4);
-        f[0] *= r * ga.x; f[1] *= r * ga.y; f[2] *= r * ga.z; f[3] *= r * ga.w; f[4] *= r * gb.x; f[5] *= r * gb.y; f[6] *= r * gb.z; f[7] *= r * gb.w;
-        *(GAS v4u*)(dst + c * 8) = pack8(f); }
-#pragma unroll
-    for (int c = 0; c < 4; ++c) { float a[8], b[8], o1[8], o2[8]; unpack8(w[4 + c], a); unpack8(w[8 + c], b);
-        const f32x4 ga0 = *(const LAS f32x4*)(g + 32 + c * 8), ga1 = *(const LAS f32x4*)(g + 32 + c * 8 + 4), gb0 = *(const LAS f32x4*)(g + 64 + c * 8), gb1 = *(const LAS f32x4*)(g + 64 + c * 8 + 4);
-        const float gA[8] = {ga0.x, ga0.y, ga0.z, ga0.w, ga1.x, ga1.y, ga1.z, ga1.w}, gB[8] = {gb0.x, gb0.y, gb0.z, gb0.w, gb1.x, gb1.y, gb1.z, gb1.w};
-#pragma unroll
-        for (int e = 0; e < 8; ++e) { const float x1 = a[e] * r * gA[e], x2 = b[e] * r * gB[e]; const float cc = half ? cs[c * 8 + e] : 1.f, s_ = half ? sn[c * 8 + e] : 0.f;
-            o1[e] = x1 * cc - x2 * s_; o2[e] = x1 * s_ + x2 * cc; }
-        *(GAS v4u*)(dst + (4 + c) * 8) = pack8(o1); *(GAS v4u*)(dst + (8 + c) * 8) = pack8(o2); }
-}
-__device__ __forceinline__ void prep_qk(const bf16* qraw, const bf16* kvraw, const bf16* proj, const float* gq, const float* gk, const float* ropec, const float* ropes, bf16* Qo, bf16* Ko,
-                                        LAS float* gl, int gw, int NGW, int tid) {
-    LAUNDER_V(tid);
-    if (tid < QKD) { gl[tid] = gq[tid] * Q_SCALE_MLA; gl[QKD + tid] = gk[tid]; }
-    __syncthreads();
-    const int lane = tid & 63, h = lane >> 1, half = lane & 1;
-    for (int m = gw; m < M; m += NGW) {
-        const int pos = m & (SEQ - 1);
-        const float* cs = ropec + pos * 32; const float* sn = ropes + pos * 32;
-        v4u qw[12], kw[12];
-        const bf16* qsrc = qraw + (size_t)m * NQ + h * QKD + half * 96;
-        const bf16* ksrc = kvraw + (size_t)m * NKV + h * 256 + half * 96;
-        const bf16* psrc = proj + (size_t)m * MLA_INP + C_KPE;
-#pragma unroll
-        for (int c = 0; c < 12; ++c) qw[c] = *(const GAS v4u*)(qsrc + c * 8);
-#pragma unroll
-        for (int c = 0; c < 12; ++c) kw[c] = (half == 0 || c < 4) ? *(const GAS v4u*)(ksrc + c * 8) : *(const GAS v4u*)(psrc + (c - 4) * 8);
-        prep_half_head(qw, gl, half, cs, sn, Qo + (size_t)m * NQ + h * QKD + half * 96);
-        prep_half_head(kw, gl + QKD, half, cs, sn, Ko + (size_t)m * NQ + h * QKD + half * 96);
-    }
-    __syncthreads();
-}
-
-template <int MODE>
-__device__ __forceinline__ void naive_attn(LAS unsigned char* lds, const bf16* Qp, int qpitch, int qhs, const bf16* Kp, int kpitch, int khs, const bf16* Vp, int vpitch, int vhs,
-                                           const bf16* Gp, int gpitch, bf16* Op, int G, int bid, int tid) {
-    LAUNDER_V(tid);
-    constexpr int DQK = MODE == 0 ? 192 : 128, DP = DQK / 8, KCH = DQK / 8;
-    LAS float* Ks = (LAS float*)lds; LAS float* Vs = Ks + 64 * DQK;
-    const int r = tid >> 3, c = tid & 7;
-    for (int item = bid; item < 128 * 16; item += G) {
-        const int bh = item >> 4, pp = item & 15, b = bh >> 5, h = bh & 31;
-        for (int pass = 0; pass < 2; ++pass) {
-            const int qb = pass ? 31 - pp : pp, t = qb * 64 + r; const size_t mrow = (size_t)b * SEQ + t;
-            float q[DP];
-#pragma unroll
-            for (int j = 0; j < DP / 8; ++j) { float f[8]; unpack8(*(const GAS v4u*)(Qp + mrow * qpitch + h * qhs + c * DP + j * 8), f);
-#pragma unroll
-                for (int e = 0; e < 8; ++e) q[j * 8 + e] = f[e]; }
-            float acc[16];
-#pragma unroll
-            for (int j = 0; j < 16; ++j) acc[j] = 0.f;
-            float m_run = -__builtin_inff(), l = 0.f, suffix = 0.f;
-            for (int ti = 0; ti <= qb; ++ti) {
-                const int kt = MODE == 0 ? ti : qb - ti;
-                __syncthreads();
-#pragma unroll
-                for (int i2 = 0; i2 < KCH * 64 / 512; ++i2) { const int ch = tid + 512 * i2, key = ch / KCH, cc = ch % KCH; float f[8];
-                    unpack8(*(const GAS v4u*)(Kp + ((size_t)b * SEQ + kt * 64 + key) * kpitch + h * khs + cc * 8), f);
-                    *(LAS f32x4*)(Ks + key * DQK + cc * 8) = (f32x4){f[0], f[1], f[2], f[3]}; *(LAS f32x4*)(Ks + key * DQK + cc * 8 + 4) = (f32x4){f[4], f[5], f[6], f[7]}; }
-#pragma unroll
-                for (int i2 = 0; i2 < 2; ++i2) { const int ch = tid + 512 * i2, key = ch >> 4, cc = ch & 15; float f[8];
-                    unpack8(*(const GAS v4u*)(Vp + ((size_t)b * SEQ + kt * 64 + key) * vpitch + h * vhs + cc * 8), f);
-                    *(LAS f32x4*)(Vs + key * 128 + cc * 8) = (f32x4){f[0], f[1], f[2], f[3]}; *(LAS f32x4*)(Vs + key * 128 + cc * 8 + 4) = (f32x4){f[4], f[5], f[6], f[7]}; }
-                __syncthreads();
-                for (int kki = 0; kki < 64; ++kki) {
-                    const int kk = MODE == 0 ? kki : 63 - kki, s = kt * 64 + kk;
-                    float dot = 0.f;
-#pragma unroll
-                    for (int j = 0; j < DP / 4; ++j) { const f32x4 kv = *(const LAS f32x4*)(Ks + kk * DQK + c * DP + j * 4); dot += q[j * 4] * kv.x + q[j * 4 + 1] * kv.y + q[j * 4 + 2] * kv.z + q[j * 4 + 3] * kv.w; }
-                    dot += __shfl_xor(dot, 1); dot += __shfl_xor(dot, 2); dot += __shfl_xor(dot, 4);
-                    float vv[16];
-#pragma unroll
-                    for (int j = 0; j < 4; ++j) { const f32x4 x = *(const LAS f32x4*)(Vs + kk * 128 + c * 16 + j * 4); vv[j * 4] = x.x; vv[j * 4 + 1] = x.y; vv[j * 4 + 2] = x.z; vv[j * 4 + 3] = x.w; }
-                    if (MODE == 0) {
-                        if (s <= t) { const float mn = fmaxf(m_run, dot), a = exp2f(m_run - mn), p = exp2f(dot - mn); l = l * a + p; m_run = mn;
-#pragma unroll
-                            for (int j = 0; j < 16; ++j) acc[j] = acc[j] * a + p * vv[j]; }
-                    } else {
-                        if (s < t) { const float z = dot * 0.6931471805599453f, lb = fminf(z, 0.f) - log1pf(expf(-fabsf(z))), w = expf(lb + suffix); suffix += lb - z;
-#pragma unroll
-                            for (int j = 0; j < 16; ++j) acc[j] += w * vv[j]; }
-                    }
-                }
-            }
-            const float inv = MODE == 0 ? 1.f / l : 1.f;
-#pragma unroll
-            for (int j = 0; j < 2; ++j) { float g[8], o[8]; unpack8(*(const GAS v4u*)(Gp + mrow * gpitch + h * 128 + c * 16 + j * 8), g);
-#pragma unroll
-                for (int e = 0; e < 8; ++e) o[e] = acc[j * 8 + e] * inv * g[e] / (1.f + expf(-g[e]));
-                *(GAS v4u*)(Op + mrow * DM + h * 128 + c * 16 + j * 8) = pack8(o); }
-        }
-    }
-    __syncthreads();
+__device__ __forceinline__ void kpe_rows(const bf16* proj, const float* gk, const float* ropec, const float* ropes, bf16* kper, float* sspe, int gw, int NGW, int lane) {
+    LAUNDER_V(lane);
+    const int tk = lane >> 3, c = lane & 7;
+    float g[8];
+#pragma unroll
+    for (int e = 0; e < 8; ++e) g[e] = gk[128 + 8 * c + e];
+    for (int m0 = 8 * gw; m0 < M; m0 += 8 * NGW) { const int m = m0 + tk, pos = m & (SEQ - 1);
+        float f[8], x[8], pr[8], o[8]; unpack8(*(const GAS v4u*)(proj + (size_t)m * MLA_INP + C_KPE + 8 * c), f);
+        float ss = 0.f;
+#pragma unroll
+        for (int e = 0; e < 8; ++e) { ss += f[e] * f[e]; x[e] = f[e] * g[e]; }
+        ss += __shfl_xor(ss, 1); ss += __shfl_xor(ss, 2); ss += __shfl_xor(ss, 4);
+        if (c == 0) sspe[m] = ss;
+#pragma unroll
+        for (int e = 0; e < 8; ++e) pr[e] = __shfl_xor(x[e], 4);
+        const float* cs = ropec + pos * 32 + (c & 3) * 8; const float* sn = ropes + pos * 32 + (c & 3) * 8;
+#pragma unroll
+        for (int e = 0; e < 8; ++e) o[e] = (c < 4) ? (x[e] * cs[e] - pr[e] * sn[e]) : (pr[e] * sn[e] + x[e] * cs[e]);
+        *(GAS v4u*)(kper + (size_t)m * 64 + 8 * c) = pack8(o); }
 }
 
 
@@ -528,20 +454,22 @@
 __device__ __forceinline__ float ex2(float x) { return __builtin_amdgcn_exp2f(x); }
 __device__ __forceinline__ float lg2(float x) { return __builtin_amdgcn_logf(x); }
 
+struct AttnP { const bf16* Q; int qpitch, qhs; const bf16* K; int kpitch, khs; const bf16* V; int vpitch, vhs; const bf16* Gt; int gpitch; bf16* O;
+               const bf16* KR; const float* sskp; const float* sspe; const float* gq; const float* gk; const float* rc; const float* rs; };
 template <int MODE>
-__device__ __forceinline__ void attn_phase(LAS unsigned char* lds, const bf16* Qp, int qpitch, int qhs, const bf16* Kp, int kpitch, int khs, const bf16* Vp, int vpitch, int vhs,
-                                           const bf16* Gp, int gpitch, bf16* Op, int G, int vcu, LAS unsigned* ecnt) {
-    constexpr int DQK = MODE == 0 ? 192 : 128, ND = DQK / 16, NDR = ND, KPITCH = DQK * 2, SHM_K = 64 * KPITCH, KP = SHM_K / 8192, VOFF = 3 * SHM_K, VR = MODE == 0 ? 3 : 4, QROFF = VOFF + VR * SHM_V;
-    constexpr bool STAG = MODE == 1;
+__device__ __forceinline__ void attn_phase(LAS unsigned char* lds, const AttnP& P, int G, int vcu, LAS unsigned* ecnt) {
+    const bf16* Qp = P.Q; const int qpitch = P.qpitch, qhs = P.qhs; const bf16* Kp = P.K; const int kpitch = P.kpitch, khs = P.khs; const bf16* Vp = P.V; const int vpitch = P.vpitch, vhs = P.vhs;
+    const bf16* Gp = P.Gt; const int gpitch = P.gpitch; bf16* Op = P.O;
+    constexpr int DQK = MODE == 0 ? 192 : 128, ND = DQK / 16, KPITCH = DQK * 2, SHM_K = 64 * KPITCH, KP = SHM_K / 8192, VOFF = 2 * SHM_K, RKOFF = VOFF + 2 * SHM_V, QROFF = RKOFF + 8192, NDR = 8;
     int tid_l = threadIdx.x; asm volatile("" : "+v"(tid_l));
     const int tid = tid_l, wid = __builtin_amdgcn_readfirstlane(tid >> 6), lane = tid & 63, r32 = lane & 31, hi = lane >> 5;
-    const bool late = STAG && wid >= 4;
-    unsigned koff[KP], voff[2];
+    unsigned koff[KP], voff[2]; bool krope[KP];
 #pragma unroll
     for (int i = 0; i < KP; ++i) { const int L = (wid * KP + i) * 1024 + lane * 16, v = L / KPITCH, sb = L % KPITCH;
         const int swz = MODE == 0 ? (((v >> 1) & 7) << 4) : ((v & 15) << 4), cb = sb ^ swz, vi = v & 31;
         const int key = (v & 32) + (vi & 3) + 4 * (vi >> 3) + 16 * ((vi >> 2) & 1);
-        koff[i] = (unsigned)(key * kpitch + (cb >> 1)); }
+        if (MODE == 0) { const int dim = cb >> 1; krope[i] = dim >= 128; koff[i] = krope[i] ? (unsigned)(key * 64 + dim - 128) : (unsigned)(key * kpitch + dim); }
+        else koff[i] = (unsigned)(key * kpitch + (cb >> 1)); }
 #pragma unroll
     for (int i = 0; i < 2; ++i) { const int L = (wid * 2 + i) * 1024 + lane * 16, sub = L >> 9, within = L & 511, kk = (sub >> 2) * 8 + (within >> 6);
         const int u = (kk & ~0xC) | ((kk & 4) << 1) | ((kk & 8) >> 1);
@@ -560,104 +488,112 @@
     for (int item = vcu; item < 512; item += G) {
         const int bh = item >> 2, pp = item & 3, b = bh >> 5, h = bh & 31;
         const bf16* Kh = Kp + (size_t)b * SEQ * kpitch + h * khs; const bf16* Vh = Vp + (size_t)b * SEQ * vpitch + h * vhs;
+        const bf16* KRh = MODE == 0 ? P.KR + (size_t)b * SEQ * 64 : nullptr;
+        if (MODE == 0) {
+            asm volatile("s_waitcnt lgkmcnt(0)\n\ts_barrier" ::: "memory");
+            LAS float* rkl = (LAS float*)(lds + RKOFF);
+#pragma unroll
+            for (int i = 0; i < SEQ / 512; ++i) { const int key = tid + 512 * i; const size_t kt_ = (size_t)b * SEQ + key; const f32x4 sk = *(const GAS f32x4*)(P.sskp + (kt_ * NH + h) * 4);
+                rkl[key] = 1.f / sqrtf((((sk.x + sk.y) + (sk.z + sk.w)) + P.sspe[kt_]) * (1.f / QKD) + EPS); }
+            asm volatile("s_waitcnt lgkmcnt(0)\n\ts_barrier" ::: "memory");
+        }
         for (int pass = 0; pass < 2; ++pass) {
             const int qb = pass ? pp : 7 - pp, qlo = qb * 256 + wid * 32, NT = 4 * (qb + 1), jmax = (qlo + 31) >> 6;
             const size_t mrow = (size_t)b * SEQ + qlo + r32;
-            bf16x8 qr[NDR];
-#pragma unroll
-            for (int d0 = 0; d0 < NDR; ++d0) qr[d0] = *(const bf16x8*)(Qp + mrow * qpitch + h * qhs + d0 * 16 + hi * 8);
+            bf16x8 qr[ND];
+#pragma unroll
+            for (int d0 = 0; d0 < ND; ++d0) qr[d0] = *(const bf16x8*)(Qp + mrow * qpitch + h * qhs + d0 * 16 + hi * 8);
             if (MODE == 0) {
-#pragma unroll
-                for (int d0 = NDR; d0 < ND; ++d0) *(LAS bf16x8*)(qrl + (d0 - NDR) * 1024) = *(const bf16x8*)(Qp + mrow * qpitch + h * qhs + d0 * 16 + hi * 8);
+                float ss = 0.f;
+#pragma unroll
+                for (int d0 = 0; d0 < ND; ++d0) { float f[8]; unpack8(__builtin_bit_cast(v4u, qr[d0]), f);
+#pragma unroll
+                    for (int e = 0; e < 8; ++e) ss += f[e] * f[e]; }
+                { auto rr = __builtin_amdgcn_permlane32_swap(__float_as_uint(ss), __float_as_uint(ss), false, false); ss = __uint_as_float(rr[0]) + __uint_as_float(rr[1]); }
+                const float rq = Q_SCALE_MLA / sqrtf(ss * (1.f / QKD) + EPS);
+#pragma unroll
+                for (int d0 = 0; d0 < 8; ++d0) { float f[8]; unpack8(__builtin_bit_cast(v4u, qr[d0]), f); const int dd = d0 * 16 + hi * 8;
+                    const f32x4 a0 = *(const GAS f32x4*)(P.gq + dd), a1 = *(const GAS f32x4*)(P.gq + dd + 4), b0 = *(const GAS f32x4*)(P.gk + dd), b1 = *(const GAS f32x4*)(P.gk + dd + 4);
+                    f[0] *= rq * a0.x * b0.x; f[1] *= rq * a0.y * b0.y; f[2] *= rq * a0.z * b0.z; f[3] *= rq * a0.w * b0.w; f[4] *= rq * a1.x * b1.x; f[5] *= rq * a1.y * b1.y; f[6] *= rq * a1.z * b1.z; f[7] *= rq * a1.w * b1.w;
+                    qr[d0] = __builtin_bit_cast(bf16x8, pack8(f)); }
+                const int pos = qlo + r32;
+#pragma unroll
+                for (int dd = 0; dd < 2; ++dd) { float x1[8], x2[8], o1[8], o2[8]; unpack8(__builtin_bit_cast(v4u, qr[8 + dd]), x1); unpack8(__builtin_bit_cast(v4u, qr[10 + dd]), x2);
+                    const int ri = dd * 16 + hi * 8;
+                    const f32x4 ga0 = *(const GAS f32x4*)(P.gq + 128 + ri), ga1 = *(const GAS f32x4*)(P.gq + 128 + ri + 4), gb0 = *(const GAS f32x4*)(P.gq + 160 + ri), gb1 = *(const GAS f32x4*)(P.gq + 160 + ri + 4);
+                    const f32x4 c0 = *(const GAS f32x4*)(P.rc + pos * 32 + ri), c1 = *(const GAS f32x4*)(P.rc + pos * 32 + ri + 4), s0 = *(const GAS f32x4*)(P.rs + pos * 32 + ri), s1 = *(const GAS f32x4*)(P.rs + pos * 32 + ri + 4);
+                    const float gA[8] = {ga0.x, ga0.y, ga0.z, ga0.w, ga1.x, ga1.y, ga1.z, ga1.w}, gB[8] = {gb0.x, gb0.y, gb0.z, gb0.w, gb1.x, gb1.y, gb1.z, gb1.w};
+                    const float cs[8] = {c0.x, c0.y, c0.z, c0.w, c1.x, c1.y, c1.z, c1.w}, sn[8] = {s0.x, s0.y, s0.z, s0.w, s1.x, s1.y, s1.z, s1.w};
+#pragma unroll
+                    for (int e = 0; e < 8; ++e) { const float a = x1[e] * gA[e], bq = x2[e] * gB[e]; o1[e] = (a * cs[e] - bq * sn[e]) * rq; o2[e] = (a * sn[e] + bq * cs[e]) * rq; }
+                    *(LAS bf16x8*)(qrl + dd * 1024) = __builtin_bit_cast(bf16x8, pack8(o1)); *(LAS bf16x8*)(qrl + (2 + dd) * 1024) = __builtin_bit_cast(bf16x8, pack8(o2)); }
             }
             f32x16 o[4];
 #pragma unroll
             for (int d0 = 0; d0 < 4; ++d0) o[d0] = f32x16{};
-            float m_reg = -1e30f, l_reg = 0.f, carry = 0.f; bool wdone = false, pend = false;
-            bf16x8 pa0, pa1, pa2, pa3;
+            float m_reg = -1e30f, l_reg = 0.f, carry = 0.f; bool wdone = false;
             LAS unsigned* ebank = ecnt + (un & 1) * 32;
-#define FA_DMA(j, kbuf, vbuf) do { const bf16* kb_ = Kh + (size_t)(j) * 64 * kpitch; const bf16* vb_ = Vh + (size_t)(j) * 64 * vpitch; \
-            _Pragma("unroll") for (int i_ = 0; i_ < KP; ++i_) __builtin_amdgcn_global_load_lds((const unsigned*)(kb_ + koff[i_]), (LAS unsigned*)(lds + (kbuf) * SHM_K + (wid * KP + i_) * 1024), 16, 0, 0); \
-            _Pragma("unroll") for (int i_ = 0; i_ < 2; ++i_) __builtin_amdgcn_global_load_lds((const unsigned*)(vb_ + voff[i_]), (LAS unsigned*)(lds + VOFF + (vbuf) * SHM_V + (wid * 2 + i_) * 1024), 16, 0, 0); } while (0)
+#define FA_DMA(j, KB) do { const bf16* kb_ = Kh + (size_t)(j) * 64 * kpitch; const bf16* vb_ = Vh + (size_t)(j) * 64 * vpitch; const bf16* kr_ = MODE == 0 ? KRh + (size_t)(j) * 64 * 64 : nullptr; \
+            _Pragma("unroll") for (int i_ = 0; i_ < KP; ++i_) __builtin_amdgcn_global_load_lds((const unsigned*)(((MODE == 0 && krope[i_]) ? kr_ : kb_) + koff[i_]), (LAS unsigned*)(lds + (KB) * SHM_K + (wid * KP + i_) * 1024), 16, 0, 0); \
+            _Pragma("unroll") for (int i_ = 0; i_ < 2; ++i_) __builtin_amdgcn_global_load_lds((const unsigned*)(vb_ + voff[i_]), (LAS unsigned*)(lds + VOFF + (KB) * SHM_V + (wid * 2 + i_) * 1024), 16, 0, 0); } while (0)
 #define FA_WAITBAR() asm volatile("s_waitcnt vmcnt(0) lgkmcnt(0)\n\ts_barrier" ::: "memory")
-#define FA_WAITBAR1() asm volatile("s_waitcnt vmcnt(%0) lgkmcnt(0)\n\ts_barrier" :: "i"(KP + 2) : "memory")
-#define FA_TRRD(dst, off) asm volatile("ds_read_b64_tr_b16 %0, %1 offset:%2" : "=&v"(dst) : "v"(vbase), "i"(off) : "memory")
-#define FA_PV_D0(d0) do { s16x4 l0, l1, l2, l3, h0, h1, h2, h3; constexpr int b_ = (d0) * 512; \
+#define FA_TRRD(dst, off) asm volatile("ds_read_b64_tr_b16 %0, %1 offset:%2" : "=&v"(dst) : "v"(vb0), "i"(off) : "memory")
+#define FA_PV_D0(d0, VB) do { s16x4 l0, l1, l2, l3, h0, h1, h2, h3; constexpr int b_ = (VB) * SHM_V + (d0) * 512; \
             FA_TRRD(l0, b_); FA_TRRD(h0, b_ + 2048); FA_TRRD(l1, b_ + 4096); FA_TRRD(h1, b_ + 6144); FA_TRRD(l2, b_ + 8192); FA_TRRD(h2, b_ + 10240); FA_TRRD(l3, b_ + 12288); FA_TRRD(h3, b_ + 14336); \
             asm volatile("s_waitcnt lgkmcnt(0)" ::: "memory"); FA_SBAR(); \
             o[d0] = __builtin_amdgcn_mfma_f32_32x32x16_bf16((bf16x8){l0[0], l0[1], l0[2], l0[3], h0[0], h0[1], h0[2], h0[3]}, pa0, o[d0], 0, 0, 0); \
             o[d0] = __builtin_amdgcn_mfma_f32_32x32x16_bf16((bf16x8){l1[0], l1[1], l1[2], l1[3], h1[0], h1[1], h1[2], h1[3]}, pa1, o[d0], 0, 0, 0); \
             o[d0] = __builtin_amdgcn_mfma_f32_32x32x16_bf16((bf16x8){l2[0], l2[1], l2[2], l2[3], h2[0], h2[1], h2[2], h2[3]}, pa2, o[d0], 0, 0, 0); \
             o[d0] = __builtin_amdgcn_mfma_f32_32x32x16_bf16((bf16x8){l3[0], l3[1], l3[2], l3[3], h3[0], h3[1], h3[2], h3[3]}, pa3, o[d0], 0, 0, 0); } while (0)
-#define FA_PV(vbuf) do { const int vbase = vb0 + (vbuf) * SHM_V; FA_PV_D0(0); FA_PV_D0(1); FA_PV_D0(2); FA_PV_D0(3); } while (0)
-
-            FA_DMA(MODE == 0 ? 0 : NT - 1, 0, 0);
-            FA_DMA(MODE == 0 ? 1 : NT - 2, 1, 1);
-            FA_WAITBAR1();
+#define FA_STEP(t, KB) do { const int j = MODE == 0 ? (t) : NT - 1 - (t); \
+            if ((t) + 1 < NT) { const int jn = MODE == 0 ? (t) + 1 : NT - 2 - (t); FA_DMA(jn, (KB) ^ 1); } \
+            if (j <= jmax && !(MODE == 1 && wdone)) { \
+                f32x16 p0 = f32x16{}, p1 = f32x16{}; \
+                _Pragma("unroll") for (int d0 = 0; d0 < ND; ++d0) { const int cb = d0 * 32 + hi * 16; const LAS unsigned char* a = lds + (KB) * SHM_K + krow + (cb ^ kswz); \
+                    const bf16x8 k0 = *(const LAS bf16x8*)a, k1 = *(const LAS bf16x8*)(a + 32 * KPITCH); \
+                    const bf16x8 qf = d0 < NDR ? qr[d0 < NDR ? d0 : 0] : *(const LAS bf16x8*)(qrl + (d0 - NDR) * 1024); \
+                    p0 = __builtin_amdgcn_mfma_f32_32x32x16_bf16(k0, qf, p0, 0, 0, 0); p1 = __builtin_amdgcn_mfma_f32_32x32x16_bf16(k1, qf, p1, 0, 0, 0); } \
+                const int kb = j * 64, dq = qlo + r32 - kb - 16 * hi; \
+                if (MODE == 0) { \
+                    { const LAS float* rkw = (const LAS float*)(lds + RKOFF) + kb; \
+                      _Pragma("unroll") for (int g_ = 0; g_ < 4; ++g_) { const f32x4 ra = *(const LAS f32x4*)(rkw + 16 * hi + 4 * g_), rb = *(const LAS f32x4*)(rkw + 32 + 16 * hi + 4 * g_); \
+                          p0[4 * g_] *= ra.x; p0[4 * g_ + 1] *= ra.y; p0[4 * g_ + 2] *= ra.z; p0[4 * g_ + 3] *= ra.w; p1[4 * g_] *= rb.x; p1[4 * g_ + 1] *= rb.y; p1[4 * g_ + 2] *= rb.z; p1[4 * g_ + 3] *= rb.w; } } \
+                    if (kb + 63 > qlo) { _Pragma("unroll") for (int r = 0; r < 16; ++r) { if (r > dq) p0[r] = NEG_INF; if (r + 32 > dq) p1[r] = NEG_INF; } } \
+                    float pmax = p0[0]; _Pragma("unroll") for (int r = 1; r < 16; ++r) pmax = fmaxf(pmax, p0[r]); _Pragma("unroll") for (int r = 0; r < 16; ++r) pmax = fmaxf(pmax, p1[r]); \
+                    { auto rr = __builtin_amdgcn_permlane32_swap(__float_as_uint(pmax), __float_as_uint(pmax), false, false); pmax = fmaxf(__uint_as_float(rr[0]), __uint_as_float(rr[1])); } \
+                    if (!__all(pmax - m_reg <= 11.5f)) { const float mn = fmaxf(m_reg, pmax), alpha = ex2(m_reg - mn); m_reg = mn; l_reg *= alpha; \
+                        _Pragma("unroll") for (int d0 = 0; d0 < 4; ++d0) _Pragma("unroll") for (int r = 0; r < 16; ++r) o[d0][r] *= alpha; } \
+                    float ps = 0.f; \
+                    _Pragma("unroll") for (int r = 0; r < 16; ++r) { p0[r] = ex2(p0[r] - m_reg); p1[r] = ex2(p1[r] - m_reg); ps += p0[r] + p1[r]; } \
+                    l_reg += ps; \
+                } else { \
+                    f32x16 e0, e1; \
+                    _Pragma("unroll") for (int r = 0; r < 16; ++r) { const float t0 = p0[r], t1 = p1[r]; \
+                        const float b0 = fminf(t0, 0.f) - lg2(1.f + ex2(-fabsf(t0))), b1 = fminf(t1, 0.f) - lg2(1.f + ex2(-fabsf(t1))); \
+                        p0[r] = b0; e0[r] = b0 - t0; p1[r] = b1; e1[r] = b1 - t1; } \
+                    if (kb + 63 >= qlo) { _Pragma("unroll") for (int r = 0; r < 16; ++r) { if (r >= dq) { p0[r] = NEG_INF; e0[r] = 0.f; } if (r + 32 >= dq) { p1[r] = NEG_INF; e1[r] = 0.f; } } } \
+                    float s0 = 0.f, s1 = 0.f; \
+                    _Pragma("unroll") for (int r = 15; r >= 0; --r) { const float x0 = e0[r], x1 = e1[r]; e0[r] = s0; e1[r] = s1; s0 += x0; s1 += x1; } \
+                    const auto r1 = __builtin_amdgcn_permlane32_swap(__float_as_uint(s0), __float_as_uint(s1), false, false); \
+                    const auto r2 = __builtin_amdgcn_permlane32_swap(__float_as_uint(s1), __float_as_uint(s0), false, false); \
+                    const float ps0 = __uint_as_float(hi ? r2[0] : r1[1]), ps1 = __uint_as_float(hi ? r1[0] : r2[1]); \
+                    const float off1 = carry + (hi ? 0.f : ps1), off0 = carry + s1 + ps1 + (hi ? 0.f : ps0); \
+                    carry += (s0 + s1) + (ps0 + ps1); \
+                    _Pragma("unroll") for (int r = 0; r < 16; ++r) { p0[r] = ex2(p0[r] + (e0[r] + off0)); p1[r] = ex2(p1[r] + (e1[r] + off1)); } \
+                } \
+                const bf16x8 pa0 = pack8p(p0, 0), pa1 = pack8p(p0, 8), pa2 = pack8p(p1, 0), pa3 = pack8p(p1, 8); \
+                FA_PV_D0(0, KB); FA_PV_D0(1, KB); FA_PV_D0(2, KB); FA_PV_D0(3, KB); \
+                if (MODE == 1) { if (__all(carry < SB_CUT)) wdone = true; } \
+            } \
+            if (MODE == 1 && wdone && lane == 0) __hip_atomic_fetch_add(ebank + (t), 1u, __ATOMIC_RELAXED, __HIP_MEMORY_SCOPE_WORKGROUP); \
+            FA_WAITBAR(); \
+            if (MODE == 1) stop = *(volatile LAS unsigned*)(ebank + (t)) == 8u; } while (0)
+
+            FA_DMA(MODE == 0 ? 0 : NT - 1, 0);
+            FA_WAITBAR();
             if (MODE == 1) { if (tid < 32) ecnt[((un + 1) & 1) * 32 + tid] = 0u; ++un; }
-            int vbuf = 0, kbuf = 0;
-            for (int t = 0; t < NT; ++t) {
-                const int j = MODE == 0 ? t : NT - 1 - t, vnext = vbuf == VR - 1 ? 0 : vbuf + 1, vprev = vbuf == 0 ? VR - 1 : vbuf - 1, knext = kbuf == 2 ? 0 : kbuf + 1;
-                if (t + 2 < NT) { const int jn = MODE == 0 ? t + 2 : NT - 3 - t; const int k2 = knext == 2 ? 0 : knext + 1, v2 = vnext == VR - 1 ? 0 : vnext + 1; FA_DMA(jn, k2, v2); }
-                if (late && pend) { FA_PV(vprev); pend = false; }
-                if (j <= jmax && !(MODE == 1 && wdone)) {
-                    f32x16 p0 = f32x16{}, p1 = f32x16{};
-                    const LAS unsigned char* kt_ = lds + kbuf * SHM_K + krow;
-#pragma unroll
-                    for (int d0 = 0; d0 < ND; ++d0) { const int cb = d0 * 32 + hi * 16; const LAS unsigned char* a = kt_ + (cb ^ kswz);
-                        const bf16x8 k0 = *(const LAS bf16x8*)a, k1 = *(const LAS bf16x8*)(a + 32 * KPITCH);
-                        const bf16x8 qf = d0 < NDR ? qr[d0 < NDR ? d0 : 0] : *(const LAS bf16x8*)(qrl + (d0 - NDR) * 1024);
-                        p0 = __builtin_amdgcn_mfma_f32_32x32x16_bf16(k0, qf, p0, 0, 0, 0); p1 = __builtin_amdgcn_mfma_f32_32x32x16_bf16(k1, qf, p1, 0, 0, 0); }
-                    const int kb = j * 64, dq = qlo + r32 - kb - 16 * hi;
-                    if (MODE == 0) {
-                        if (kb + 63 > qlo) {
-#pragma unroll
-                            for (int r = 0; r < 16; ++r) { if (r > dq) p0[r] = NEG_INF; if (r + 32 > dq) p1[r] = NEG_INF; } }
-                        float pmax = p0[0];
-#pragma unroll
-                        for (int r = 1; r < 16; ++r) pmax = fmaxf(pmax, p0[r]);
-#pragma unroll
-                        for (int r = 0; r < 16; ++r) pmax = fmaxf(pmax, p1[r]);
-                        { auto rr = __builtin_amdgcn_permlane32_swap(__float_as_uint(pmax), __float_as_uint(pmax), false, false); pmax = fmaxf(__uint_as_float(rr[0]), __uint_as_float(rr[1])); }
-                        if (!__all(pmax - m_reg <= 11.5f)) { const float mn = fmaxf(m_reg, pmax), alpha = ex2(m_reg - mn); m_reg = mn; l_reg *= alpha;
-#pragma unroll
-                            for (int d0 = 0; d0 < 4; ++d0)
-#pragma unroll
-                                for (int r = 0; r < 16; ++r) o[d0][r] *= alpha; }
-                        float ps = 0.f;
-#pragma unroll
-                        for (int r = 0; r < 16; ++r) { p0[r] = ex2(p0[r] - m_reg); p1[r] = ex2(p1[r] - m_reg); ps += p0[r] + p1[r]; }
-                        l_reg += ps;
-                    } else {
-                        f32x16 e0, e1;
-#pragma unroll
-                        for (int r = 0; r < 16; ++r) { const float t0 = p0[r], t1 = p1[r];
-                            const float b0 = fminf(t0, 0.f) - lg2(1.f + ex2(-fabsf(t0))), b1 = fminf(t1, 0.f) - lg2(1.f + ex2(-fabsf(t1)));
-                            p0[r] = b0; e0[r] = b0 - t0; p1[r] = b1; e1[r] = b1 - t1; }
-                        if (kb + 63 >= qlo) {
-#pragma unroll
-                            for (int r = 0; r < 16; ++r) { if (r >= dq) { p0[r] = NEG_INF; e0[r] = 0.f; } if (r + 32 >= dq) { p1[r] = NEG_INF; e1[r] = 0.f; } } }
-                        float s0 = 0.f, s1 = 0.f;
-#pragma unroll
-                        for (int r = 15; r >= 0; --r) { const float x0 = e0[r], x1 = e1[r]; e0[r] = s0; e1[r] = s1; s0 += x0; s1 += x1; }
-                        const auto r1 = __builtin_amdgcn_permlane32_swap(__float_as_uint(s0), __float_as_uint(s1), false, false);
-                        const auto r2 = __builtin_amdgcn_permlane32_swap(__float_as_uint(s1), __float_as_uint(s0), false, false);
-                        const float ps0 = __uint_as_float(hi ? r2[0] : r1[1]), ps1 = __uint_as_float(hi ? r1[0] : r2[1]);
-                        const float off1 = carry + (hi ? 0.f : ps1), off0 = carry + s1 + ps1 + (hi ? 0.f : ps0);
-                        carry += (s0 + s1) + (ps0 + ps1);
-#pragma unroll
-                        for (int r = 0; r < 16; ++r) { p0[r] = ex2(p0[r] + (e0[r] + off0)); p1[r] = ex2(p1[r] + (e1[r] + off1)); }
-                        if (__all(carry < SB_CUT)) wdone = true;
-                    }
-                    pa0 = pack8p(p0, 0); pa1 = pack8p(p0, 8); pa2 = pack8p(p1, 0); pa3 = pack8p(p1, 8);
-                    if (late) pend = true; else FA_PV(vbuf);
-                }
-                if (MODE == 1 && wdone && lane == 0) __hip_atomic_fetch_add(ebank + t, 1u, __ATOMIC_RELAXED, __HIP_MEMORY_SCOPE_WORKGROUP);
-                if (t + 2 < NT) FA_WAITBAR1(); else FA_WAITBAR();
-                if (MODE == 1) { if (*(volatile LAS unsigned*)(ebank + t) == 8u) { vbuf = vnext; break; } }
-                vbuf = vnext; kbuf = knext;
-            }
-            if (late && pend) { const int vprev = vbuf == 0 ? VR - 1 : vbuf - 1; FA_PV(vprev); pend = false; }
+            bool stop = false;
+            for (int t = 0; t < NT; t += 2) { FA_STEP(t, 0); if (MODE == 1 && stop) break; FA_STEP(t + 1, 1); if (MODE == 1 && stop) break; }
             float inv = 1.f;
             if (MODE == 0) { auto rr = __builtin_amdgcn_permlane32_swap(__float_as_uint(l_reg), __float_as_uint(l_reg), false, false); inv = 1.f / (__uint_as_float(rr[0]) + __uint_as_float(rr[1])); }
             int lane_e = lane; asm volatile("" : "+v"(lane_e));
@@ -671,15 +607,13 @@
                     const float y0 = o[d0][g4 * 4 + 0] * inv * g0 * __builtin_amdgcn_rcpf(1.f + ex2(-1.4426950408889634f * g0)), y1 = o[d0][g4 * 4 + 1] * inv * g1 * __builtin_amdgcn_rcpf(1.f + ex2(-1.4426950408889634f * g1));
                     const float y2 = o[d0][g4 * 4 + 2] * inv * g2 * __builtin_amdgcn_rcpf(1.f + ex2(-1.4426950408889634f * g2)), y3 = o[d0][g4 * 4 + 3] * inv * g3 * __builtin_amdgcn_rcpf(1.f + ex2(-1.4426950408889634f * g3));
                     v2u w; w.x = cvtpk(y0, y1); w.y = cvtpk(y2, y3); *(GAS v2u*)(orow + d0 * 32 + g4 * 8) = w; }
-            asm volatile("s_waitcnt lgkmcnt(0)\n\ts_barrier" ::: "memory");
         }
     }
 #undef FA_DMA
 #undef FA_WAITBAR
-#undef FA_WAITBAR1
 #undef FA_TRRD
 #undef FA_PV_D0
-#undef FA_PV
+#undef FA_STEP
 }
 }
 struct Args { const float* in[13]; float* out; unsigned char* ws; int ph_lo, ph_hi; };
@@ -708,7 +642,8 @@
     const float* x_in = args.in[0]; float* out = args.out;
     float* ropec = (float*)(ws + WS_ROPE); float* ropes = ropec + SEQ * 32;
     bf16* XB = (bf16*)(ws + A_XN); bf16* PROJ = (bf16*)(ws + A_PROJ);
-    bf16* QRAW = (bf16*)(ws + A_QRAW); bf16* KVRAW = (bf16*)(ws + A_KVRAW); bf16* Qb = (bf16*)(ws + A_Q); bf16* Kb = (bf16*)(ws + A_K); bf16* OG = (bf16*)(ws + A_OG);
+    bf16* QRAW = (bf16*)(ws + A_QRAW); bf16* KVRAW = (bf16*)(ws + A_KVRAW); bf16* OG = (bf16*)(ws + A_OG);
+    bf16* KPER = (bf16*)(ws + A_KPER); float* SSPE = (float*)(ws + A_SSPE); float* SSKP = (float*)(ws + A_SSKP);
     unsigned long long* SSX = (unsigned long long*)(ws + WS_SS);
     unsigned long long* SSQ = SSX + 4 * M; unsigned long long* SSKV = SSX + 6 * M;
 
@@ -732,7 +667,7 @@
     SEAM(0);
 
     for (int L = 0; L < 2; ++L) {
-        const int pb = 1 + 8 * L;
+        const int pb = 1 + 7 * L;
         unsigned char* wl = ws + WS_W + (size_t)L * W_LAYER;
         const float* xa = (L == 0) ? x_in : (const float*)out;
         if (IN(pb + 0)) { pg8::Gemm g{XB, (const bf16*)(wl + W_IN_MLA), M, MLA_INP, DM, DM}; pg8::StaticOrder S; S.init(M, MLA_INP, G, bx);
@@ -740,35 +675,28 @@
             pg8::gemm_phase<pg8::EpiBf16S<1>, pg8::StaticOrder, PG8_ALIGN, PG8_SP2>(lds + RING_OFF, g, S, E); }
         SEAM(pb + 0);
         if (IN(pb + 1)) {
+            kpe_rows(PROJ, args.in[8] + (size_t)L * QKD, ropec, ropes, KPER, SSPE, gw, NGW, lane);
             { pg8::Gemm g{PROJ, (const bf16*)(wl + W_QB), M, NQ, QL, MLA_INP}; pg8::StaticOrder S; S.init(M, NQ, G, bx);
               pg8::EpiBf16S<0> E{QRAW, NQ, SSQ + (size_t)L * M, 1.f / QL, nullptr, nullptr}; pg8::gemm_phase<pg8::EpiBf16S<0>, pg8::StaticOrder, PG8_ALIGN, PG8_SP2>(lds + RING_OFF, g, S, E); }
             { pg8::Gemm g{PROJ + C_KVLAT, (const bf16*)(wl + W_KVB), M, NKV, KVL, MLA_INP}; pg8::StaticOrder S; S.init(M, NKV, G, bx);
-              pg8::EpiBf16S<0> E{KVRAW, NKV, SSKV + (size_t)L * M, 1.f / KVL, nullptr, nullptr}; pg8::gemm_phase<pg8::EpiBf16S<0>, pg8::StaticOrder, PG8_ALIGN, PG8_SP2>(lds + RING_OFF, g, S, E); }
+              pg8::EpiKV E{KVRAW, NKV, SSKV + (size_t)L * M, 1.f / KVL, SSKP}; pg8::gemm_phase<pg8::EpiKV, pg8::StaticOrder, PG8_ALIGN, PG8_SP2>(lds + RING_OFF, g, S, E); }
         }
         SEAM(pb + 1);
-        if (IN(pb + 2)) prep_qk(QRAW, KVRAW, PROJ, args.in[7] + (size_t)L * QKD, args.in[8] + (size_t)L * QKD, ropec, ropes, Qb, Kb, (LAS float*)(lds + RING_OFF), gw, NGW, tid);
+        if (IN(pb + 2)) { const fa::AttnP P{QRAW, NQ, QKD, KVRAW, NKV, 256, KVRAW + 128, NKV, 256, PROJ + C_GATE, MLA_INP, OG, KPER, SSKP, SSPE, args.in[7] + (size_t)L * QKD, args.in[8] + (size_t)L * QKD, ropec, ropes};
+            fa::attn_phase<0>(lds, P, G, vcu, (LAS unsigned*)(lds + LDSCTL_OFF)); }
         SEAM(pb + 2);
-#if FAST_ATTN_MLA
-        if (IN(pb + 3)) fa::attn_phase<0>(lds, Qb, NQ, QKD, Kb, NQ, QKD, KVRAW + 128, NKV, 256, PROJ + C_GATE, MLA_INP, OG, G, vcu, (LAS unsigned*)(lds + LDSCTL_OFF));
-#else
-        if (IN(pb + 3)) naive_attn<0>(lds, Qb, NQ, QKD, Kb, NQ, QKD, KVRAW + 128, NKV, 256, PROJ + C_GATE, MLA_INP, OG, G, bx, tid);
-#endif
+        if (IN(pb + 3)) { pg8::Gemm g{OG, (const bf16*)(wl + W_OUT_MLA), M, DM, DM, DM}; pg8::StaticOrder S; S.init(M, DM, G, bx);
+            pg8::EpiResF32X E{xa, out, DM, XB, SSX + (size_t)(2 * L + 1) * M}; pg8::gemm_phase<pg8::EpiResF32X, pg8::StaticOrder, PG8_ALIGN, PG8_SP2>(lds + RING_OFF, g, S, E); }
         SEAM(pb + 3);
-        if (IN(pb + 4)) { pg8::Gemm g{OG, (const bf16*)(wl + W_OUT_MLA), M, DM, DM, DM}; pg8::StaticOrder S; S.init(M, DM, G, bx);
-            pg8::EpiResF32X E{xa, out, DM, XB, SSX + (size_t)(2 * L + 1) * M}; pg8::gemm_phase<pg8::EpiResF32X, pg8::StaticOrder, PG8_ALIGN, PG8_SP2>(lds + RING_OFF, g, S, E); }
+        if (IN(pb + 4)) { pg8::Gemm g{XB, (const bf16*)(wl + W_IN_SB), M, SB_IN, DM, DM}; pg8::StaticOrder S; S.init(M, SB_IN, G, bx);
+            pg8::EpiBf16S<0> E{PROJ, SB_IN, SSX + (size_t)(2 * L + 1) * M, 1.f / DM, nullptr, nullptr}; pg8::gemm_phase<pg8::EpiBf16S<0>, pg8::StaticOrder, PG8_ALIGN, PG8_SP2>(lds + RING_OFF, g, S, E); }
         SEAM(pb + 4);
-        if (IN(pb + 5)) { pg8::Gemm g{XB, (const bf16*)(wl + W_IN_SB), M, SB_IN, DM, DM}; pg8::StaticOrder S; S.init(M, SB_IN, G, bx);
-            pg8::EpiBf16S<0> E{PROJ, SB_IN, SSX + (size_t)(2 * L + 1) * M, 1.f / DM, nullptr, nullptr}; pg8::gemm_phase<pg8::EpiBf16S<0>, pg8::StaticOrder, PG8_ALIGN, PG8_SP2>(lds + RING_OFF, g, S, E); }
+        if (IN(pb + 5)) { const fa::AttnP P{PROJ, SB_IN, 128, PROJ + C_SBK, SB_IN, 128, PROJ + C_SBV, SB_IN, 128, PROJ + C_SBG, SB_IN, OG, nullptr, nullptr, nullptr, nullptr, nullptr, nullptr, nullptr};
+            fa::attn_phase<1>(lds, P, G, vcu, (LAS unsigned*)(lds + LDSCTL_OFF)); }
         SEAM(pb + 5);
-#if FAST_ATTN_SB
-        if (IN(pb + 6)) fa::attn_phase<1>(lds, PROJ, SB_IN, 128, PROJ + C_SBK, SB_IN, 128, PROJ + C_SBV, SB_IN, 128, PROJ + C_SBG, SB_IN, OG, G, vcu, (LAS unsigned*)(lds + LDSCTL_OFF));
-#else
-        if (IN(pb + 6)) naive_attn<1>(lds, PROJ, SB_IN, 128, PROJ + C_SBK, SB_IN, 128, PROJ + C_SBV, SB_IN, 128, PROJ + C_SBG, SB_IN, OG, G, bx, tid);
-#endif
+        if (IN(pb + 6)) { pg8::Gemm g{OG, (const bf16*)(wl + W_OUT_SB), M, DM, DM, DM}; pg8::StaticOrder S; S.init(M, DM, G, bx);
+            pg8::EpiResF32X E{out, out, DM, (L == 0) ? XB : (bf16*)nullptr, SSX + (size_t)2 * M}; pg8::gemm_phase<pg8::EpiResF32X, pg8::StaticOrder, PG8_ALIGN, PG8_SP2>(lds + RING_OFF, g, S, E); }
         SEAM(pb + 6);
-        if (IN(pb + 7)) { pg8::Gemm g{OG, (const bf16*)(wl + W_OUT_SB), M, DM, DM, DM}; pg8::StaticOrder S; S.init(M, DM, G, bx);
-            pg8::EpiResF32X E{out, out, DM, (L == 0) ? XB : (bf16*)nullptr, SSX + (size_t)2 * M}; pg8::gemm_phase<pg8::EpiResF32X, pg8::StaticOrder, PG8_ALIGN, PG8_SP2>(lds + RING_OFF, g, S, E); }
-        SEAM(pb + 7);
     }
 #undef IN
 #undef SEAM
```

Measured after the change: 5.024 ms. 1.05x faster.
